# Performance work log

Hardware: AMD Instinct MI355X
Metric: run time of the kernel (lower is better)

Reference implementation:

```python
"""Two layers of a hybrid parallel-head-group backbone for a diffusion / flow-matching generator.

Inputs: x (BATCH, SEQ, D_MODEL) noisy latent tokens on a grid of width GRID_W (row = t // GRID_W,
col = t % GRID_W); c (BATCH, D_MODEL) conditioning vector; ctx (BATCH, CTX_LEN, D_MODEL) context
prefix tokens; c_ctx (D_MODEL,) learned modulation vector for context tokens; per-layer weights
stacked on a leading DEPTH axis. Output: latent stream (BATCH, SEQ, D_MODEL).
Each layer: adaLN-modulated pre-RMSNorm -> one combined input projection whose columns feed three
parallel head groups (differential attention | windowed GQA with sink | bidirectional RG-LRU) ->
concatenation -> one output projection -> gated residual; then adaLN-modulated pre-RMSNorm ->
gated MLP with a depthwise conv over positions -> gated residual.
"""
import math
import jax
import jax.numpy as jnp
from jax import lax
import numpy as np

D_MODEL = 1024
BATCH = 8
SEQ = 4096
DEPTH = 2

GRID_W = 64
CTX_LEN = 256
N_MOD = 6
EPS = 1e-6
NEG_INF = -1e30
ROPE_BASE = 10000.0
BLOCK = 128
DA_HEADS = 4
DA_QK_DIM = 32
DA_V_DIM = 64
HEAD_DIM = 64
SW_HEADS = 6
SW_KV_HEADS = 2
SW_GROUP = SW_HEADS // SW_KV_HEADS
WINDOW = 128
LRU_WIDTH = 384
LRU_BLOCKS = 6
LRU_BLOCK_DIM = LRU_WIDTH // LRU_BLOCKS
LRU_CONV = 4
LRU_C = 8.0
D_MIX = DA_HEADS * DA_V_DIM + SW_HEADS * HEAD_DIM + LRU_WIDTH
IN_SIZES = (DA_HEADS * 2 * DA_QK_DIM, DA_HEADS * 2 * DA_QK_DIM, DA_HEADS * DA_V_DIM,
            SW_HEADS * HEAD_DIM, SW_KV_HEADS * HEAD_DIM, SW_KV_HEADS * HEAD_DIM,
            LRU_WIDTH, LRU_WIDTH)
D_IN = sum(IN_SIZES)
D_FF = 2816
FFN_CONV = 3


F32 = jnp.float32


def rms_norm(x, gain):
    xf = x.astype(F32)
    y = xf * lax.rsqrt(jnp.mean(xf * xf, axis=-1, keepdims=True) + EPS)
    return (y * gain.astype(F32)).astype(x.dtype)


def modulate(h, shift, scale):
    return h * (1 + scale) + shift


def axial_rope_tables(rows, head_dim):
    row = jnp.repeat(jnp.arange(rows, dtype=F32), GRID_W)
    col = jnp.tile(jnp.arange(GRID_W, dtype=F32), rows)
    quarter = head_dim // 4
    inv_freq = ROPE_BASE ** (-jnp.arange(quarter, dtype=F32) / quarter)
    ang = jnp.concatenate([row[:, None] * inv_freq, col[:, None] * inv_freq], axis=-1)
    return jnp.cos(ang), jnp.sin(ang)


def apply_rope(x, cos, sin):
    xf = x.astype(F32)
    half = x.shape[-1] // 2
    x1, x2 = xf[..., :half], xf[..., half:]
    shape = (1, cos.shape[0]) + (1,) * (x.ndim - 3) + (half,)
    cs, sn = cos.reshape(shape), sin.reshape(shape)
    return jnp.concatenate([x1 * cs - x2 * sn, x1 * sn + x2 * cs], axis=-1).astype(x.dtype)


def dwconv(x, w, b, left):
    k_width = w.shape[0]
    t_len = x.shape[1]
    xp = jnp.pad(x, ((0, 0), (left, k_width - 1 - left), (0, 0)))
    out = b
    for k in range(k_width):
        out = out + xp[:, k:k + t_len] * w[k]
    return out


def linear_scan(a, b, h0):
    def combine(l, r):
        return (l[0] * r[0], r[0] * l[1] + r[1])
    a_cum, b_cum = lax.associative_scan(combine, (a, b), axis=1)
    return a_cum * h0[:, None] + b_cum


def da_qkv(aq, ak, av, q_gain, k_gain, rope):
    bsz, t_len = aq.shape[:2]
    q = rms_norm(aq.reshape(bsz, t_len, DA_HEADS, 2, DA_QK_DIM), q_gain)
    k = rms_norm(ak.reshape(bsz, t_len, DA_HEADS, 2, DA_QK_DIM), k_gain)
    v = av.reshape(bsz, t_len, DA_HEADS, DA_V_DIM)
    if rope is not None:
        q = apply_rope(q, rope[0], rope[1])
        k = apply_rope(k, rope[0], rope[1])
    return q, k, v


def diff_attention(q, k, v, qc, kc, vc, lam, lambda_init, sub_gain, ctx_out):
    bsz, n_tok = q.shape[:2]
    scale = DA_QK_DIM ** -0.5

    def attend(qb, keys, vals):
        s = jnp.einsum('bqhmd,bkhmd->bhmqk', qb, keys).astype(F32) * scale
        p = jax.nn.softmax(s, axis=-1)
        w = p[:, :, 0] - lam * p[:, :, 1]
        return jnp.einsum('bhqk,bkhd->bqhd', w.astype(vals.dtype), vals)

    def finish(o):
        return (rms_norm(o, sub_gain) * (1.0 - lambda_init)).reshape(o.shape[0], o.shape[1], -1)

    k_all = jnp.concatenate([kc, k], axis=1)
    v_all = jnp.concatenate([vc, v], axis=1)
    n_blk = n_tok // BLOCK
    qb = q.reshape((bsz, n_blk, BLOCK) + q.shape[2:]).swapaxes(0, 1)
    o = lax.map(lambda blk: attend(blk, k_all, v_all), qb)
    y = finish(o.swapaxes(0, 1).reshape(bsz, n_tok, DA_HEADS, DA_V_DIM))
    yc = finish(attend(qc, kc, vc)) if ctx_out else None
    return y, yc


def sw_qkv(bq, bk, bv, q_gain, k_gain, rope):
    bsz, t_len = bq.shape[:2]
    q = rms_norm(bq.reshape(bsz, t_len, SW_HEADS, HEAD_DIM), q_gain)
    k = rms_norm(bk.reshape(bsz, t_len, SW_KV_HEADS, HEAD_DIM), k_gain)
    v = bv.reshape(bsz, t_len, SW_KV_HEADS, HEAD_DIM)
    if rope is not None:
        q = apply_rope(q, rope[0], rope[1])
        k = apply_rope(k, rope[0], rope[1])
    return q, k, v


def window_attention(q, k, v, qc, kc, vc, sink, ctx_out):
    bsz, n_tok = q.shape[:2]
    n_ctx = kc.shape[1]
    n_blk = n_tok // BLOCK
    scale = HEAD_DIM ** -0.5
    sink_l = sink.astype(F32).reshape(SW_KV_HEADS, SW_GROUP, 1, 1)

    def band(t):
        tp = jnp.pad(t, ((0, 0), (BLOCK, BLOCK), (0, 0), (0, 0)))
        tp = tp.reshape(bsz, n_blk + 2, BLOCK, SW_KV_HEADS, HEAD_DIM)
        bd = jnp.concatenate([tp[:, :-2], tp[:, 1:-1], tp[:, 2:]], axis=2)
        return bd.swapaxes(0, 1)

    kb, vb = band(k), band(v)
    qb = q.reshape(bsz, n_blk, BLOCK, SW_KV_HEADS, SW_GROUP, HEAD_DIM).swapaxes(0, 1)
    qi = jnp.arange(BLOCK)
    kj = jnp.arange(3 * BLOCK) - BLOCK

    def one_block(args):
        n, qblk, kblk, vblk = args
        qpos = n * BLOCK + qi
        kpos = n * BLOCK + kj
        valid = ((jnp.abs(qpos[:, None] - kpos[None, :]) <= WINDOW)
                 & (kpos >= 0)[None, :] & (kpos < n_tok)[None, :])
        s_lat = jnp.einsum('bqkgd,bjkd->bkgqj', qblk, kblk).astype(F32) * scale
        s_lat = jnp.where(valid, s_lat, NEG_INF)
        s_ctx = jnp.einsum('bqkgd,bckd->bkgqc', qblk, kc).astype(F32) * scale
        sink_col = jnp.broadcast_to(sink_l, s_ctx.shape[:-1] + (1,))
        p = jax.nn.softmax(jnp.concatenate([s_ctx, s_lat, sink_col], axis=-1), axis=-1)
        p_ctx = p[..., :n_ctx]
        p_lat = p[..., n_ctx:n_ctx + 3 * BLOCK]
        return (jnp.einsum('bkgqc,bckd->bqkgd', p_ctx.astype(vc.dtype), vc)
                + jnp.einsum('bkgqj,bjkd->bqkgd', p_lat.astype(vblk.dtype), vblk))

    o = lax.map(one_block, (jnp.arange(n_blk), qb, kb, vb))
    y = o.swapaxes(0, 1).reshape(bsz, n_tok, SW_HEADS * HEAD_DIM)
    yc = None
    if ctx_out:
        qcg = qc.reshape(bsz, n_ctx, SW_KV_HEADS, SW_GROUP, HEAD_DIM)
        s = jnp.einsum('bqkgd,bckd->bkgqc', qcg, kc).astype(F32) * scale
        sink_col = jnp.broadcast_to(sink_l, s.shape[:-1] + (1,))
        p = jax.nn.softmax(jnp.concatenate([s, sink_col], axis=-1), axis=-1)[..., :n_ctx]
        yc = jnp.einsum('bkgqc,bckd->bqkgd', p.astype(vc.dtype), vc).reshape(bsz, n_ctx, -1)
    return y, yc


def rglru_gates(xs, conv_w, conv_b, wa, ba, wx, bx, lam_param):
    xc = dwconv(xs, conv_w, conv_b, LRU_CONV - 1)
    xblk = xc.reshape(xc.shape[0], xc.shape[1], LRU_BLOCKS, LRU_BLOCK_DIM)
    r = jax.nn.sigmoid(jnp.einsum('bthi,hij->bthj', xblk, wa).reshape(xc.shape) + ba)
    i = jax.nn.sigmoid(jnp.einsum('bthi,hij->bthj', xblk, wx).reshape(xc.shape) + bx)
    log_a = -LRU_C * r.astype(F32) * jax.nn.softplus(-lam_param.astype(F32))
    a = jnp.exp(log_a)
    b = jnp.sqrt(-jnp.expm1(2.0 * log_a)) * (i * xc).astype(F32)
    return a, b


def rglru_mixer(cx, cg, cxc, cgc, lp, ctx_out):
    bsz = cx.shape[0]
    lat_sum = 0.0
    ctx_sum = 0.0
    for d in range(2):
        flip = (lambda t: t[:, ::-1]) if d == 1 else (lambda t: t)
        params = (lp['lru_conv_w'][d], lp['lru_conv_b'][d], lp['lru_wa'][d], lp['lru_ba'][d],
                  lp['lru_wx'][d], lp['lru_bx'][d], lp['lru_lambda'][d])
        a_c, b_c = rglru_gates(flip(cxc), *params)
        h_c = linear_scan(a_c, b_c, jnp.zeros((bsz, LRU_WIDTH), F32))
        a_l, b_l = rglru_gates(flip(cx), *params)
        h_l = linear_scan(a_l, b_l, h_c[:, -1])
        lat_sum = lat_sum + flip(h_l)
        ctx_sum = ctx_sum + flip(h_c)
    y = (lat_sum * jax.nn.gelu(cg.astype(F32), approximate=True)).astype(cx.dtype)
    yc = (ctx_sum * jax.nn.gelu(cgc.astype(F32), approximate=True)).astype(cxc.dtype) if ctx_out else None
    return y, yc


def conv_ffn(h, lp):
    up = h @ lp['w_up']
    gate, val = jnp.split(up, 2, axis=-1)
    gate = dwconv(gate, lp['ffn_conv_w'], lp['ffn_conv_b'], (FFN_CONV - 1) // 2)
    return (jax.nn.silu(gate) * val) @ lp['w_down']


def hybrid_layer(x, xc, c, c_ctx, lp, lambda_init, rope_a, rope_b, ctx_out):
    mod = jax.nn.silu(c) @ lp['w_mod'] + lp['b_mod']
    mod_c = jax.nn.silu(c_ctx) @ lp['w_mod'] + lp['b_mod']
    sh1, sc1, g1, sh2, sc2, g2 = [m[:, None] for m in jnp.split(mod, N_MOD, axis=-1)]
    sh1c, sc1c, g1c, sh2c, sc2c, g2c = jnp.split(mod_c, N_MOD, axis=-1)

    h = modulate(rms_norm(x, lp['norm1_gain']), sh1, sc1)
    hc = modulate(rms_norm(xc, lp['norm1_gain']), sh1c, sc1c)
    split_pts = np.cumsum(IN_SIZES)[:-1].tolist()
    aq, ak, av, bq, bk, bv, cx, cg = jnp.split(h @ lp['w_in'], split_pts, axis=-1)
    aqc, akc, avc, bqc, bkc, bvc, cxc, cgc = jnp.split(hc @ lp['w_in'], split_pts, axis=-1)

    lam = (jnp.exp(jnp.sum(lp['da_lam_q1'].astype(F32) * lp['da_lam_k1'].astype(F32)))
           - jnp.exp(jnp.sum(lp['da_lam_q2'].astype(F32) * lp['da_lam_k2'].astype(F32)))
           + lambda_init)
    qa, ka, va = da_qkv(aq, ak, av, lp['da_q_gain'], lp['da_k_gain'], rope_a)
    qac, kac, vac = da_qkv(aqc, akc, avc, lp['da_q_gain'], lp['da_k_gain'], None)
    ya, yac = diff_attention(qa, ka, va, qac, kac, vac, lam, lambda_init, lp['da_sub_gain'], ctx_out)

    qb, kb, vb = sw_qkv(bq, bk, bv, lp['sw_q_gain'], lp['sw_k_gain'], rope_b)
    qbc, kbc, vbc = sw_qkv(bqc, bkc, bvc, lp['sw_q_gain'], lp['sw_k_gain'], None)
    yb, ybc = window_attention(qb, kb, vb, qbc, kbc, vbc, lp['sw_sink'], ctx_out)

    yc_, ycc = rglru_mixer(cx, cg, cxc, cgc, lp, ctx_out)

    y = jnp.concatenate([ya, yb, yc_], axis=-1) @ lp['w_out']
    x = x + g1 * y
    x = x + g2 * conv_ffn(modulate(rms_norm(x, lp['norm2_gain']), sh2, sc2), lp)
    if ctx_out:
        yctx = jnp.concatenate([yac, ybc, ycc], axis=-1) @ lp['w_out']
        xc = xc + g1c * yctx
        xc = xc + g2c * conv_ffn(modulate(rms_norm(xc, lp['norm2_gain']), sh2c, sc2c), lp)
    return x, xc


def setup_inputs(seed: int = 0) -> dict:
    key = jax.random.key(seed)
    ks = iter(jax.random.split(key, 40))
    D = D_MODEL

    def nrm(shape, scale):
        return jax.random.normal(next(ks), shape, F32) * scale

    def gain(shape):
        return 1.0 + nrm(shape, 0.02)

    x = nrm((BATCH, SEQ, D), 1.0)
    c = nrm((BATCH, D), 1.0)
    ctx = nrm((BATCH, CTX_LEN, D), 1.0)
    c_ctx = nrm((D,), 1.0)
    w_mod = nrm((DEPTH, D, N_MOD * D), 0.3 * D ** -0.5)
    b_mod = nrm((DEPTH, N_MOD * D), 0.02)
    norm1_gain = gain((DEPTH, D))
    norm2_gain = gain((DEPTH, D))
    w_in = nrm((DEPTH, D, D_IN), D ** -0.5)
    da_q_gain = gain((DEPTH, DA_QK_DIM))
    da_k_gain = gain((DEPTH, DA_QK_DIM))
    da_lam_q1 = nrm((DEPTH, DA_QK_DIM), 0.1)
    da_lam_k1 = nrm((DEPTH, DA_QK_DIM), 0.1)
    da_lam_q2 = nrm((DEPTH, DA_QK_DIM), 0.1)
    da_lam_k2 = nrm((DEPTH, DA_QK_DIM), 0.1)
    da_sub_gain = gain((DEPTH, DA_V_DIM))
    sw_q_gain = gain((DEPTH, HEAD_DIM))
    sw_k_gain = gain((DEPTH, HEAD_DIM))
    sw_sink = nrm((DEPTH, SW_HEADS), 1.0)
    lru_conv_w = nrm((DEPTH, 2, LRU_CONV, LRU_WIDTH), LRU_CONV ** -0.5)
    lru_conv_b = nrm((DEPTH, 2, LRU_WIDTH), 0.02)
    lru_wa = nrm((DEPTH, 2, LRU_BLOCKS, LRU_BLOCK_DIM, LRU_BLOCK_DIM), LRU_BLOCK_DIM ** -0.5)
    lru_ba = nrm((DEPTH, 2, LRU_WIDTH), 0.02)
    lru_wx = nrm((DEPTH, 2, LRU_BLOCKS, LRU_BLOCK_DIM, LRU_BLOCK_DIM), LRU_BLOCK_DIM ** -0.5)
    lru_bx = nrm((DEPTH, 2, LRU_WIDTH), 0.02)
    a_min, a_max = 0.9 ** (1.0 / LRU_C), 0.999 ** (1.0 / LRU_C)
    a = jax.random.uniform(next(ks), (DEPTH, 2, LRU_WIDTH), F32, a_min, a_max)
    lru_lambda = jnp.log(a) - jnp.log1p(-a)
    w_out = nrm((DEPTH, D_MIX, D), D_MIX ** -0.5)
    w_up = nrm((DEPTH, D, 2 * D_FF), D ** -0.5)
    ffn_conv_w = nrm((DEPTH, FFN_CONV, D_FF), FFN_CONV ** -0.5)
    ffn_conv_b = nrm((DEPTH, D_FF), 0.02)
    w_down = nrm((DEPTH, D_FF, D), D_FF ** -0.5)
    return {'x': x, 'c': c, 'ctx': ctx, 'c_ctx': c_ctx, 'w_mod': w_mod, 'b_mod': b_mod,
            'norm1_gain': norm1_gain, 'norm2_gain': norm2_gain, 'w_in': w_in,
            'da_q_gain': da_q_gain, 'da_k_gain': da_k_gain, 'da_lam_q1': da_lam_q1,
            'da_lam_k1': da_lam_k1, 'da_lam_q2': da_lam_q2, 'da_lam_k2': da_lam_k2,
            'da_sub_gain': da_sub_gain, 'sw_q_gain': sw_q_gain, 'sw_k_gain': sw_k_gain,
            'sw_sink': sw_sink, 'lru_conv_w': lru_conv_w, 'lru_conv_b': lru_conv_b,
            'lru_wa': lru_wa, 'lru_ba': lru_ba, 'lru_wx': lru_wx, 'lru_bx': lru_bx,
            'lru_lambda': lru_lambda, 'w_out': w_out, 'w_up': w_up, 'ffn_conv_w': ffn_conv_w,
            'ffn_conv_b': ffn_conv_b, 'w_down': w_down}


def reference(x, c, ctx, c_ctx, w_mod, b_mod, norm1_gain, norm2_gain, w_in, da_q_gain, da_k_gain,
              da_lam_q1, da_lam_k1, da_lam_q2, da_lam_k2, da_sub_gain, sw_q_gain, sw_k_gain,
              sw_sink, lru_conv_w, lru_conv_b, lru_wa, lru_ba, lru_wx, lru_bx, lru_lambda,
              w_out, w_up, ffn_conv_w, ffn_conv_b, w_down):
    n_tok = x.shape[1]
    rows = n_tok // GRID_W
    rope_a = axial_rope_tables(rows, DA_QK_DIM)
    rope_b = axial_rope_tables(rows, HEAD_DIM)
    xc = ctx
    for i in range(DEPTH):
        lp = dict(w_mod=w_mod[i], b_mod=b_mod[i], norm1_gain=norm1_gain[i], norm2_gain=norm2_gain[i],
                  w_in=w_in[i], da_q_gain=da_q_gain[i], da_k_gain=da_k_gain[i],
                  da_lam_q1=da_lam_q1[i], da_lam_k1=da_lam_k1[i], da_lam_q2=da_lam_q2[i],
                  da_lam_k2=da_lam_k2[i], da_sub_gain=da_sub_gain[i], sw_q_gain=sw_q_gain[i],
                  sw_k_gain=sw_k_gain[i], sw_sink=sw_sink[i], lru_conv_w=lru_conv_w[i],
                  lru_conv_b=lru_conv_b[i], lru_wa=lru_wa[i], lru_ba=lru_ba[i], lru_wx=lru_wx[i],
                  lru_bx=lru_bx[i], lru_lambda=lru_lambda[i], w_out=w_out[i], w_up=w_up[i],
                  ffn_conv_w=ffn_conv_w[i], ffn_conv_b=ffn_conv_b[i], w_down=w_down[i])
        lambda_init = 0.8 - 0.6 * math.exp(-0.3 * i)
        x, xc = hybrid_layer(x, xc, c, c_ctx, lp, lambda_init, rope_a, rope_b, i < DEPTH - 1)
    return x
```

## Files before the change

kernel.hip:

```cpp
#include <hip/hip_runtime.h>
#include <hip/hip_cooperative_groups.h>
#include <math.h>
#include <stdint.h>
#include <cstdio>
namespace cg = cooperative_groups;
namespace pg8 {
#define PG8_LAS __attribute__((address_space(3)))
typedef unsigned short bf16_t;
typedef short bf16x8 __attribute__((ext_vector_type(8)));
typedef float f32x4 __attribute__((ext_vector_type(4)));
typedef unsigned u32x4 __attribute__((ext_vector_type(4)));
constexpr int BM = 256, BK = 64, HALF = 128, HTB = HALF * BK * 2  , STAGE_BYTES = 8 * HTB, NXCD = 8, WGM = 8;

__host__ __device__ __forceinline__ int lds_byte(int r, int c) { const int st = (r >> 4) * 2 + (c >> 5), rr = r & 15, cc = c & 31, ob = rr * 64 + cc * 2; return st * 1024 + (ob ^ (((ob >> 9) & 1) << 5)); }
__host__ __device__ __forceinline__ void stage_rc(int b, int& R, int& C) { const int st = b / 1024, sb = b % 1024, swz = sb ^ (((sb >> 9) & 1) << 5); R = (st >> 1) * 16 + swz / 64; C = (st & 1) * 32 + (swz % 64) / 2; }
__host__ __device__ __forceinline__ int perm32(int rho) { const int n = rho >> 4, i = rho & 15; return 8 * (i >> 2) + 4 * n + (i & 3); }

struct Unit { int pm, pn; };
struct Gemm { const bf16_t* A; const bf16_t* Bt; int M, N, K; };

struct StaticOrder {
    int nM, nN, nwg, G, c;
    __host__ __device__ void init(int M, int N, int G_, int c_) { nM = M / BM; nN = N / BM; nwg = nM * nN; G = G_; c = c_; }
    __host__ __device__ bool next(int i, Unit& u) const {
        const long L = (long)i * G + c; if (L >= nwg) return false;
        int wgid = (int)L; { const int q = nwg / NXCD, r = nwg % NXCD, xcd = wgid % NXCD, off = wgid / NXCD; wgid = (xcd < r ? xcd * (q + 1) : r * (q + 1) + (xcd - r) * q) + off; }
        const int nig = WGM * nN, gid = wgid / nig, fm = gid * WGM, gsz = (nM - fm) < WGM ? (nM - fm) : WGM;
        u.pm = fm + ((wgid % nig) % gsz); u.pn = (wgid % nig) / gsz; return true;
    }
    __device__ __forceinline__ void a_ready(const Unit&) const {}
    __device__ __forceinline__ void done(const Unit&) const {}
};


template <class Epi, class Sched, bool ALIGN_EPI = false, bool SP2 = false>
__device__ __forceinline__ void gemm_phase(PG8_LAS unsigned char* lds, const Gemm g, const Sched& S, const Epi& E, const int tid) {
    const int wid = __builtin_amdgcn_readfirstlane(tid >> 6), lane = tid & 63, wr = wid >> 2, wc = wid & 3, fr = lane & 15, fq = lane >> 4;
    const int K = g.K, nt = K / BK;
    unsigned voffA[2], voffB[2];
#pragma unroll
    for (int i = 0; i < 2; ++i) { int R, C; stage_rc(tid * 16 + i * 8192, R, C); const int Rb = Epi::PERM ? ((R & ~31) + perm32(R & 31)) : R;
        voffA[i] = (unsigned)(R * K + C) * 2u; voffB[i] = (unsigned)(Rb * K + C) * 2u; }
    const size_t kstep = (size_t)(BK * 2);
    const size_t hstep = (size_t)HALF * K * 2;
    const size_t tstep = 2 * hstep;
    const unsigned ldsw = (unsigned)wid * 1024u;
    const int aoff = lds_byte(wr * 64 + fr, fq * 8), boff = lds_byte(wc * 32 + fr, fq * 8);
#define PG8_SA(b, h) (((b) * 2 + (h)) * HTB)
#define PG8_SB(b, h) ((4 + (b) * 2 + (h)) * HTB)
#define PG8_STAGE(bufoff, gbase, voff) do { _Pragma("unroll") for (int _i = 0; _i < 2; ++_i) \
        __builtin_amdgcn_global_load_lds((const unsigned*)((const char*)(gbase) + (voff)[_i]), (PG8_LAS unsigned*)(lds + (bufoff) + ldsw + _i * 8192), 16, 0, 0); } while (0)
#define PG8_LDA(dst, b, h) do { _Pragma("unroll") for (int m = 0; m < 4; ++m) _Pragma("unroll") for (int k = 0; k < 2; ++k) dst[m][k] = *(const PG8_LAS bf16x8*)(lds + PG8_SA(b, h) + aoff + m * 2048 + k * 1024); } while (0)
#define PG8_LDB(dst, b, h) do { _Pragma("unroll") for (int n = 0; n < 2; ++n) _Pragma("unroll") for (int k = 0; k < 2; ++k) dst[n][k] = *(const PG8_LAS bf16x8*)(lds + PG8_SB(b, h) + boff + n * 2048 + k * 1024); } while (0)
#define PG8_MMA(ai, bj, At, Bt) do { __builtin_amdgcn_s_setprio(1); _Pragma("unroll") for (int m = 0; m < 4; ++m) _Pragma("unroll") for (int n = 0; n < 2; ++n) _Pragma("unroll") for (int k = 0; k < 2; ++k) \
        acc[ai][bj][m][n] = __builtin_amdgcn_mfma_f32_16x16x32_bf16(Bt[n][k], At[m][k], acc[ai][bj][m][n], 0, 0, 0); __builtin_amdgcn_s_setprio(0); } while (0)
#define PG8_WAIT_V(n) asm volatile("s_waitcnt vmcnt(" #n ")" ::: "memory")
#define PG8_WAIT_L(n) asm volatile("s_waitcnt lgkmcnt(" #n ")" ::: "memory")
#define PG8_BAR __builtin_amdgcn_s_barrier()
#define PG8_SCHED __builtin_amdgcn_sched_barrier(0)
    Unit cur, nxt; int ui = 0;
    if (!S.next(0, cur)) return;
    f32x4 acc[2][2][4][2];
#pragma unroll
    for (int a = 0; a < 2; ++a)
#pragma unroll
        for (int b = 0; b < 2; ++b)
#pragma unroll
            for (int m = 0; m < 4; ++m)
#pragma unroll
                for (int n = 0; n < 2; ++n) acc[a][b][m][n] = (f32x4){0.f, 0.f, 0.f, 0.f};
    bf16x8 At[4][2], B0[2][2], B1[2][2];
    const char* cA = (const char*)g.A + (size_t)cur.pm * tstep; const char* cB = (const char*)g.Bt + (size_t)cur.pn * tstep;
    S.a_ready(cur);
    if constexpr (SP2) {
        PG8_STAGE(PG8_SB(0, 0), cB, voffB); PG8_STAGE(PG8_SB(0, 1), cB + hstep, voffB); PG8_STAGE(PG8_SA(0, 0), cA, voffA); PG8_STAGE(PG8_SA(0, 1), cA + hstep, voffA);
        if (wr == 1) PG8_BAR;
        PG8_WAIT_V(2); PG8_BAR;
        PG8_STAGE(PG8_SB(1, 0), cB + kstep, voffB); PG8_STAGE(PG8_SA(1, 0), cA + kstep, voffA); PG8_STAGE(PG8_SB(1, 1), cB + hstep + kstep, voffB);
        PG8_WAIT_V(6); PG8_BAR;
    } else {
        PG8_STAGE(PG8_SB(0, 0), cB, voffB); PG8_STAGE(PG8_SA(0, 0), cA, voffA); PG8_STAGE(PG8_SB(0, 1), cB + hstep, voffB); PG8_STAGE(PG8_SA(0, 1), cA + hstep, voffA);
        if (wr == 1) PG8_BAR;
        PG8_WAIT_V(4); PG8_BAR;
        PG8_STAGE(PG8_SB(1, 0), cB + kstep, voffB); PG8_STAGE(PG8_SA(1, 0), cA + kstep, voffA); PG8_STAGE(PG8_SB(1, 1), cB + hstep + kstep, voffB);
        PG8_WAIT_V(6); PG8_BAR;
    }
    for (;;) {
        const bool has_next = S.next(ui + 1, nxt);
        const char* nA = has_next ? (const char*)g.A + (size_t)nxt.pm * tstep : cA; const char* nB = has_next ? (const char*)g.Bt + (size_t)nxt.pn * tstep : cB;
        for (int t = 0; t < nt; t += 2) {
            const bool last = (t == nt - 2);
            const char* a1 = cA + (size_t)(t + 1) * kstep;
            const char* a2 = last ? nA : cA + (size_t)(t + 2) * kstep; const char* b2 = last ? nB : cB + (size_t)(t + 2) * kstep;
            const char* a3 = a2 + kstep; const char* b3 = b2 + kstep;
            if (last && has_next) S.a_ready(nxt);
            if constexpr (SP2) {
            PG8_LDB(B0, 0, 0); PG8_LDB(B1, 0, 1); PG8_SCHED; PG8_LDA(At, 0, 0); PG8_STAGE(PG8_SA(1, 1), a1 + hstep, voffA);
            PG8_WAIT_V(8); PG8_WAIT_L(0); PG8_BAR; PG8_MMA(0, 0, At, B0); PG8_MMA(0, 1, At, B1); PG8_BAR; PG8_SCHED;
            PG8_LDA(At, 0, 1); PG8_STAGE(PG8_SB(0, 0), b2, voffB); PG8_STAGE(PG8_SB(0, 1), b2 + hstep, voffB); PG8_STAGE(PG8_SA(0, 0), a2, voffA);
            PG8_WAIT_V(8); PG8_WAIT_L(0); PG8_BAR; PG8_MMA(1, 0, At, B0); PG8_MMA(1, 1, At, B1); PG8_BAR; PG8_SCHED;
            PG8_LDB(B0, 1, 0); PG8_LDB(B1, 1, 1); PG8_SCHED; PG8_LDA(At, 1, 0); PG8_STAGE(PG8_SA(0, 1), a2 + hstep, voffA);
            PG8_WAIT_V(8); PG8_WAIT_L(0); PG8_BAR; PG8_MMA(0, 0, At, B0); PG8_MMA(0, 1, At, B1); PG8_BAR; PG8_SCHED;
            PG8_LDA(At, 1, 1); PG8_STAGE(PG8_SB(1, 0), b3, voffB); PG8_STAGE(PG8_SB(1, 1), b3 + hstep, voffB); PG8_STAGE(PG8_SA(1, 0), a3, voffA);
            PG8_WAIT_V(8); PG8_WAIT_L(0); PG8_BAR; PG8_MMA(1, 0, At, B0); PG8_MMA(1, 1, At, B1); PG8_BAR; PG8_SCHED;
            } else {
            PG8_LDB(B0, 0, 0); PG8_SCHED; PG8_LDA(At, 0, 0); PG8_STAGE(PG8_SA(1, 1), a1 + hstep, voffA);
            PG8_WAIT_L(8); PG8_BAR; PG8_WAIT_L(0); PG8_MMA(0, 0, At, B0); PG8_BAR; PG8_SCHED;
            PG8_LDB(B1, 0, 1); PG8_STAGE(PG8_SB(0, 0), b2, voffB);
            PG8_BAR; PG8_WAIT_L(0); PG8_MMA(0, 1, At, B1); PG8_BAR;
            PG8_LDA(At, 0, 1); PG8_STAGE(PG8_SA(0, 0), a2, voffA);
            PG8_BAR; PG8_WAIT_L(0); PG8_MMA(1, 0, At, B0); PG8_BAR; PG8_SCHED;
            PG8_STAGE(PG8_SB(0, 1), b2 + hstep, voffB);
            PG8_WAIT_V(6); PG8_BAR; PG8_MMA(1, 1, At, B1); PG8_BAR;
            PG8_LDB(B0, 1, 0); PG8_SCHED; PG8_LDA(At, 1, 0); PG8_STAGE(PG8_SA(0, 1), a2 + hstep, voffA);
            PG8_WAIT_L(8); PG8_BAR; PG8_WAIT_L(0); PG8_MMA(0, 0, At, B0); PG8_BAR; PG8_SCHED;
            PG8_LDB(B1, 1, 1); PG8_STAGE(PG8_SB(1, 0), b3, voffB);
            PG8_BAR; PG8_WAIT_L(0); PG8_MMA(0, 1, At, B1); PG8_BAR;
            PG8_LDA(At, 1, 1); PG8_STAGE(PG8_SA(1, 0), a3, voffA);
            PG8_BAR; PG8_WAIT_L(0); PG8_MMA(1, 0, At, B0); PG8_BAR; PG8_SCHED;
            PG8_STAGE(PG8_SB(1, 1), b3 + hstep, voffB);
            PG8_WAIT_V(6); PG8_BAR; PG8_MMA(1, 1, At, B1); PG8_BAR;
            }
        }
        if constexpr (ALIGN_EPI) { if (wr == 0) PG8_BAR; }
        if constexpr (!Epi::AFTER_DRAIN) { E(acc, cur, wr, wc, fr, fq); S.done(cur); }
        if (!has_next) break;
#pragma unroll
        for (int a = 0; a < 2; ++a)
#pragma unroll
            for (int b = 0; b < 2; ++b)
#pragma unroll
                for (int m = 0; m < 4; ++m)
#pragma unroll
                    for (int n = 0; n < 2; ++n) acc[a][b][m][n] = (f32x4){0.f, 0.f, 0.f, 0.f};
        cur = nxt; cA = nA; cB = nB; ++ui;
        if constexpr (ALIGN_EPI) { if (wr == 1) PG8_BAR; }
    }
    PG8_WAIT_V(0);
    if constexpr (!ALIGN_EPI) { if (wr == 0) PG8_BAR; }
    PG8_BAR;
    if constexpr (Epi::AFTER_DRAIN) { E.fused(acc, cur, wr, wc, fr, fq, lds, wid, lane); S.done(cur); }
#undef PG8_SA
#undef PG8_SB
#undef PG8_STAGE
#undef PG8_LDA
#undef PG8_LDB
#undef PG8_MMA
#undef PG8_WAIT_V
#undef PG8_WAIT_L
#undef PG8_BAR
#undef PG8_SCHED
}
}

#ifndef PG8_SP2
#define PG8_SP2 true
#endif

namespace mk {
using pg8::bf16_t; using pg8::f32x4; using pg8::Unit;
#define LAS __attribute__((address_space(3)))
typedef unsigned u32x2 __attribute__((ext_vector_type(2)));
typedef unsigned u32x4 __attribute__((ext_vector_type(4)));
constexpr int D = 1024, NB = 8, T = 4096, C = 256, RB = C + T, MALL = NB * RB, NTILE = MALL / 256, TPB = RB / 256  ;
constexpr int DIN = 2176, DINP = 2304, DMIX = 1024, DFF = 2816, NMOD = 6, LW = 384;
constexpr float EPS = 1e-6f, LOG2E = 1.4426950408889634f;
constexpr float QSA = 0.17677669529663687f * LOG2E, QSB = 0.125f * LOG2E;
constexpr int O_AQ = 0, O_AK = 256, O_AV = 512, O_BQ = 768, O_BK = 1152, O_BV = 1280, O_CX = 1408, O_CG = 1792;
constexpr int NWAVES = 8, NTHREADS = 512;
constexpr size_t MiB = 1u << 20;
constexpr size_t WS_CTL = 0;
constexpr size_t WS_WIN = 1 * MiB;
constexpr size_t WS_WOUT = 10 * MiB;
constexpr size_t WS_WUP = 14 * MiB;
constexpr size_t WS_WDN = 36 * MiB;
constexpr size_t WS_MOD = 47 * MiB;
constexpr size_t WS_BIAS1 = WS_MOD + 512 * 1024;
constexpr size_t WS_BIAS2 = WS_BIAS1 + 256 * 1024;
constexpr size_t WS_TAB = WS_BIAS2 + 512 * 1024;
constexpr size_t WS_TAB64 = WS_TAB + 4096, WS_PAR = WS_TAB64 + 8192;
constexpr int PAR_STRIDE = 512, PR_GQ32 = 0, PR_GK32 = 32, PR_GQ64 = 64, PR_GK64 = 128, PR_SUBG = 192, PR_SINK = 256, PR_LAM = 272, PR_MA = 273, PR_MB = 274, PR_LI = 275;
constexpr size_t WS_GAIN = WS_PAR + 8192;
constexpr size_t WS_FFNP = WS_GAIN + 16384;
constexpr size_t WS_SS1 = 49 * MiB;
constexpr size_t WS_SS2 = WS_SS1 + 3 * MiB;
constexpr size_t WS_LRU = 55 * MiB;
constexpr size_t WS_XC = 56 * MiB;
constexpr size_t WS_SIDE = 64 * MiB;
constexpr size_t WS_VN = 73 * MiB;
constexpr size_t WS_P = 141 * MiB;
constexpr size_t WS_Y = 294 * MiB;
constexpr size_t WS_U = WS_P;
constexpr size_t WS_END = 362 * MiB;
static_assert(WS_FFNP + 2 * 4 * DFF * 4 <= WS_SS1 && WS_SS2 + (size_t)MALL * 64 <= WS_LRU && WS_SIDE + (size_t)NTILE * 6 * DFF * 4 <= WS_VN && WS_U + (size_t)MALL * DFF * 2 <= WS_END && WS_P + (size_t)MALL * DINP * 2 <= WS_Y && WS_Y + (size_t)MALL * D * 2 <= WS_END && WS_VN + (size_t)MALL * D * 2 <= WS_P, "ws map");
constexpr int LDS_BYTES = 147456;

__device__ __forceinline__ unsigned f2bf(float f) { unsigned u = __builtin_bit_cast(unsigned, f); return (u + 0x7fffu + ((u >> 16) & 1u)) >> 16; }
__device__ __forceinline__ unsigned pk2(float lo, float hi) { return f2bf(lo) | (f2bf(hi) << 16); }
__device__ __forceinline__ float bf2f(unsigned short h) { return __builtin_bit_cast(float, (unsigned)h << 16); }
__device__ __forceinline__ float sigmoidf_(float x) { return 1.f / (1.f + __expf(-x)); }
__device__ __forceinline__ float siluf_(float x) { return x * sigmoidf_(x); }
#define LDS_WAIT() asm volatile("s_waitcnt lgkmcnt(0)" ::: "memory")

struct Frame {
    LAS unsigned char* lds;
    int tid, lane, wave, vcu, G, bid;
    const float* const* inp; int zero; float* out; unsigned char* ws;
    __device__ __forceinline__ const float* in_(int k) const { return inp[k + zero]; }
};

__device__ __forceinline__ int map_in(int n) {
    const int tile = n >> 8, lc = n & 255;
    if (tile <= 1) { const int s = lc >> 5, bj = (lc >> 4) & 1, q = lc & 15; return (tile << 8) + 128 * bj + 32 * (s >> 1) + 16 * (s & 1) + q; }
    if (tile == 3 || tile == 4) { const int z = lc >> 6, bj = (lc >> 5) & 1, q = lc & 31; return (tile << 8) + 128 * bj + 32 * z + q; }
    return n;
}
__device__ __forceinline__ int map_up(int n) { if (n < DFF) return 256 * (n >> 7) + (n & 127); const int c = n - DFF; return 256 * (c >> 7) + 128 + (c & 127); }

template <int MAP> __device__ __forceinline__ void transpose_item(const float* __restrict__ W, int K, int N, bf16_t* __restrict__ WT, LAS float* scr, int item, int lane) {
    const int nblk = N / 32, kb = item / nblk, nb = item % nblk, k0 = 64 * kb, n0 = 32 * nb;
#pragma unroll 8
    for (int i = 0; i < 32; ++i) { const int kk = 2 * i + (lane >> 5); scr[kk * 33 + (lane & 31)] = W[(size_t)(k0 + kk) * N + n0 + (lane & 31)]; }
    LDS_WAIT(); asm volatile("" ::: "memory");
    const int c = lane & 7;
#pragma unroll
    for (int j = 0; j < 4; ++j) { const int n = (lane >> 3) + 8 * j; const LAS float* s = scr + (8 * c) * 33 + n;
        u32x4 o; o.x = pk2(s[0 * 33], s[1 * 33]); o.y = pk2(s[2 * 33], s[3 * 33]); o.z = pk2(s[4 * 33], s[5 * 33]); o.w = pk2(s[6 * 33], s[7 * 33]);
        const int nl = n0 + n; const int row = MAP == 1 ? map_in(nl) : (MAP == 2 ? map_up(nl) : nl);
        *(u32x4*)(WT + (size_t)row * K + k0 + 8 * c) = o; }
    LDS_WAIT(); asm volatile("" ::: "memory");
}

__device__ __forceinline__ void gemv9_item(Frame& F, LAS float* vecs, LAS float* red, const float* __restrict__ W, int ldw, int n0, float* __restrict__ out, int ldo, const float* __restrict__ addb) {
    float acc[9];
#pragma unroll
    for (int v = 0; v < 9; ++v) acc[v] = 0.f;
    const int kb = F.wave * 128;
#pragma unroll 2
    for (int k = 0; k < 128; k += 4) {
        float w[4];
#pragma unroll
        for (int i = 0; i < 4; ++i) w[i] = W[(size_t)(kb + k + i) * ldw + n0 + F.lane];
#pragma unroll
        for (int v = 0; v < 9; ++v) { const f32x4 x = *(const LAS f32x4*)(vecs + v * 1024 + kb + k); acc[v] += x[0] * w[0] + x[1] * w[1] + x[2] * w[2] + x[3] * w[3]; }
    }
#pragma unroll
    for (int v = 0; v < 9; ++v) red[(F.wave * 9 + v) * 64 + F.lane] = acc[v];
    __syncthreads();
    for (int e = F.tid; e < 9 * 64; e += NTHREADS) { const int v = e >> 6, ln = e & 63; float s = 0.f;
#pragma unroll
        for (int w8 = 0; w8 < 8; ++w8) s += red[(w8 * 9 + v) * 64 + ln];
        out[(size_t)v * ldo + n0 + ln] = s + (addb ? addb[n0 + ln] : 0.f); }
    __syncthreads();
}

__device__ const float INVF16[16] = {1.000000000e+00f, 5.623413324e-01f, 3.162277639e-01f, 1.778279394e-01f, 1.000000015e-01f, 5.623413250e-02f, 3.162277490e-02f, 1.778279431e-02f,
                                     9.999999776e-03f, 5.623413250e-03f, 3.162277630e-03f, 1.778279431e-03f, 1.000000047e-03f, 5.623413017e-04f, 3.162277571e-04f, 1.778279402e-04f};
__device__ __forceinline__ void phase_p0a(Frame& F) {
    const float* w_in = F.in_(8); const float* w_out = F.in_(26); const float* w_up = F.in_(27); const float* w_down = F.in_(30);
    bf16_t* WIN = (bf16_t*)(F.ws + WS_WIN); bf16_t* WOUT = (bf16_t*)(F.ws + WS_WOUT); bf16_t* WUP = (bf16_t*)(F.ws + WS_WUP); bf16_t* WDN = (bf16_t*)(F.ws + WS_WDN);
    LAS float* scr = (LAS float*)(F.lds + F.wave * 16384);
    const int gw = F.vcu * NWAVES + F.wave, NGW = F.G * NWAVES;
    constexpr int I_IN = 16 * (DIN / 32), I_OUT = 16 * 32, I_UP = 16 * (2 * DFF / 32), I_DN = (DFF / 64) * 32, I_L = I_IN + I_OUT + I_UP + I_DN;
    for (int it = gw; it < 2 * I_L; it += NGW) {
        const int l = it / I_L; int r = it % I_L;
        if (r < I_IN) { transpose_item<1>(w_in + (size_t)l * D * DIN, D, DIN, WIN + (size_t)l * DINP * D, scr, r, F.lane); continue; } r -= I_IN;
        if (r < I_OUT) { transpose_item<0>(w_out + (size_t)l * DMIX * D, DMIX, D, WOUT + (size_t)l * D * DMIX, scr, r, F.lane); continue; } r -= I_OUT;
        if (r < I_UP) { transpose_item<2>(w_up + (size_t)l * D * 2 * DFF, D, 2 * DFF, WUP + (size_t)l * 2 * DFF * D, scr, r, F.lane); continue; } r -= I_UP;
        transpose_item<0>(w_down + (size_t)l * DFF * D, DFF, D, WDN + (size_t)l * D * DFF, scr, r, F.lane);
    }
    { const int gt = F.vcu * NTHREADS + F.tid, NGT = F.G * NTHREADS; constexpr int PER = (DINP - DIN) * D * 2 / 16;
      for (int e = gt; e < 2 * PER; e += NGT) { const int l = e / PER, o = e % PER; *(u32x4*)((unsigned char*)(WIN + ((size_t)l * DINP + DIN) * D) + (size_t)o * 16) = (u32x4){0u, 0u, 0u, 0u}; } }
    __syncthreads();
    LAS float* vecs = (LAS float*)F.lds; LAS float* red = vecs + 9 * 1024;
    const float* cvec = F.in_(1); const float* cctx = F.in_(3); const float* w_mod = F.in_(4); const float* b_mod = F.in_(5);
    float* MOD = (float*)(F.ws + WS_MOD);
    bool staged = false;
    for (int item = F.bid; item < 2 * 96; item += F.G) {
        if (!staged) { for (int e = F.tid; e < 9 * 1024; e += NTHREADS) { const int v = e >> 10, k = e & 1023; vecs[e] = siluf_(v < 8 ? cvec[v * D + k] : cctx[k]); } __syncthreads(); staged = true; }
        const int l = item / 96, n0 = (item % 96) * 64;
        gemv9_item(F, vecs, red, w_mod + (size_t)l * D * NMOD * D, NMOD * D, n0, MOD + (size_t)l * 9 * NMOD * D, NMOD * D, b_mod + (size_t)l * NMOD * D);
    }
    if (F.bid == F.G - 1) {
        float* tab32 = (float*)(F.ws + WS_TAB); float* tab64 = (float*)(F.ws + WS_TAB64);
        for (int idx = F.tid; idx < 64 * 8 + 64 * 16; idx += NTHREADS) {
            int quarter, pos, fi; float* dst;
            if (idx < 64 * 8) { quarter = 8; pos = idx / 8; fi = idx % 8; dst = tab32 + idx * 2; }
            else { const int j = idx - 64 * 8; quarter = 16; pos = j / 16; fi = j % 16; dst = tab64 + j * 2; }
            const float invf = INVF16[fi * (16 / quarter)];
            const float x = (float)pos * invf;
            const float kf = rintf(x * 0.636619772f); const int kq = (int)kf;
            float r = fmaf(-kf, 1.5703125f, x); r = fmaf(-kf, 4.837512969970703125e-4f, r); r = fmaf(-kf, 7.54978995489188216e-8f, r);
            const float r2 = r * r;
            const float sp = r + r * r2 * (-1.6666654611e-1f + r2 * (8.3321608736e-3f + r2 * (-1.9515295891e-4f)));
            const float cp = 1.0f - 0.5f * r2 + r2 * r2 * (4.166664568298827e-2f + r2 * (-1.388731625493765e-3f + r2 * 2.443315711809948e-5f));
            const int qd = kq & 3;
            const float sv = qd == 0 ? sp : (qd == 1 ? cp : (qd == 2 ? -sp : -cp)), cv = qd == 0 ? cp : (qd == 1 ? -sp : (qd == 2 ? -cp : sp));
            dst[0] = cv; dst[1] = sv;
        }
        float* par = (float*)(F.ws + WS_PAR);
        for (int e = F.tid; e < 2 * 262; e += NTHREADS) { const int l = e / 262, i = e % 262; float v;
            if (i < 32) v = F.in_(9)[l * 32 + i]; else if (i < 64) v = F.in_(10)[l * 32 + i - 32]; else if (i < 128) v = F.in_(16)[l * 64 + i - 64]; else if (i < 192) v = F.in_(17)[l * 64 + i - 128];
            else if (i < 256) v = F.in_(15)[l * 64 + i - 192]; else v = F.in_(18)[l * 6 + i - 256];
            par[l * PAR_STRIDE + i] = v; }
        { float* gn = (float*)(F.ws + WS_GAIN); for (int e = F.tid; e < 4 * D; e += NTHREADS) gn[e] = e < 2 * D ? F.in_(6)[e] : F.in_(7)[e - 2 * D];
          float* fp = (float*)(F.ws + WS_FFNP); for (int e = F.tid; e < 2 * 4 * DFF; e += NTHREADS) { const int l = e / (4 * DFF), i = e % (4 * DFF); fp[e] = i < 3 * DFF ? F.in_(28)[(size_t)l * 3 * DFF + i] : F.in_(29)[(size_t)l * DFF + i - 3 * DFF]; } }
        if (F.tid < 2) {
            const int l = F.tid; const float li = 0.8f - 0.6f * expf(-0.3f * (float)l);
            const float* lq1 = F.in_(11) + l * 32; const float* lk1 = F.in_(12) + l * 32; const float* lq2 = F.in_(13) + l * 32; const float* lk2 = F.in_(14) + l * 32;
            float s1 = 0.f, s2 = 0.f; for (int i = 0; i < 32; ++i) { s1 += lq1[i] * lk1[i]; s2 += lq2[i] * lk2[i]; }
            float mq = 0.f, mk_ = 0.f; for (int i = 0; i < 32; ++i) { mq = fmaxf(mq, fabsf(F.in_(9)[l * 32 + i])); mk_ = fmaxf(mk_, fabsf(F.in_(10)[l * 32 + i])); }
            float nq = 0.f, nk = 0.f; for (int i = 0; i < 64; ++i) { nq = fmaxf(nq, fabsf(F.in_(16)[l * 64 + i])); nk = fmaxf(nk, fabsf(F.in_(17)[l * 64 + i])); }
            float mb = QSB * 64.f * nq * nk; for (int i = 0; i < 6; ++i) mb = fmaxf(mb, F.in_(18)[l * 6 + i] * LOG2E);
            par[l * PAR_STRIDE + PR_LAM] = expf(s1) - expf(s2) + li; par[l * PAR_STRIDE + PR_MA] = QSA * 32.f * mq * mk_; par[l * PAR_STRIDE + PR_MB] = mb; par[l * PAR_STRIDE + PR_LI] = li;
        }
    }
}

__device__ __forceinline__ void phase_p0b(Frame& F) {
    LAS float* vecs = (LAS float*)F.lds; LAS float* red = vecs + 9 * 1024;
    const float* MOD = (const float*)(F.ws + WS_MOD); float* B1 = (float*)(F.ws + WS_BIAS1); float* B2 = (float*)(F.ws + WS_BIAS2);
    const float* w_in = F.in_(8); const float* w_up = F.in_(27);
    constexpr int I1 = DIN / 64, I2 = 2 * DFF / 64, IL = I1 + I2;
    for (int item = F.bid; item < 2 * IL; item += F.G) {
        const int l = item / IL; int r = item % IL; const bool is1 = r < I1; if (!is1) r -= I1;
        __syncthreads();
        for (int e = F.tid; e < 9 * 1024; e += NTHREADS) { const int v = e >> 10, k = e & 1023; vecs[e] = MOD[((size_t)l * 9 + v) * NMOD * D + (is1 ? 0 : 3) * D + k]; }
        __syncthreads();
        if (is1) gemv9_item(F, vecs, red, w_in + (size_t)l * D * DIN, DIN, r * 64, B1 + (size_t)l * 9 * DINP, DINP, nullptr);
        else gemv9_item(F, vecs, red, w_up + (size_t)l * D * 2 * DFF, 2 * DFF, r * 64, B2 + (size_t)l * 9 * 2 * DFF, 2 * DFF, nullptr);
    }
    { const int gt = F.vcu * NTHREADS + F.tid; if (gt < 2 * 9 * (DINP - DIN)) { const int lv = gt / (DINP - DIN), n = gt % (DINP - DIN); B1[(size_t)lv * DINP + DIN + n] = 0.f; } }
    const float* x = F.in_(0); const float* ctx = F.in_(2); const float* g1 = F.in_(6);
    bf16_t* VN = (bf16_t*)(F.ws + WS_VN); float* SS1 = (float*)(F.ws + WS_SS1);
    const int gw = F.vcu * NWAVES + F.wave, NGW = F.G * NWAVES;
    for (int g = gw; g < MALL; g += NGW) {
        const int b = g / RB, r = g % RB; const int v = r < C ? 8 : b;
        const float* src = r < C ? ctx + ((size_t)b * C + r) * D : x + ((size_t)b * T + (r - C)) * D;
        const float* sc = MOD + ((size_t)0 * 9 + v) * NMOD * D + 1 * D;
        float s = 0.f;
#pragma unroll
        for (int j = 0; j < 4; ++j) { const int n = 4 * F.lane + 256 * j; const f32x4 xv = *(const f32x4*)(src + n); const f32x4 gv = *(const f32x4*)(g1 + n); const f32x4 sv = *(const f32x4*)(sc + n);
            s += xv[0] * xv[0] + xv[1] * xv[1] + xv[2] * xv[2] + xv[3] * xv[3];
            u32x2 o; o.x = pk2(xv[0] * gv[0] * (1.f + sv[0]), xv[1] * gv[1] * (1.f + sv[1])); o.y = pk2(xv[2] * gv[2] * (1.f + sv[2]), xv[3] * gv[3] * (1.f + sv[3]));
            *(u32x2*)(VN + (size_t)g * D + n) = o; }
#pragma unroll
        for (int o = 1; o < 64; o <<= 1) s += __shfl_xor(s, o);
        if (F.lane == 0) *(f32x4*)(SS1 + (size_t)g * 4) = (f32x4){s, 0.f, 0.f, 0.f};
    }
}

struct Order {
    pg8::StaticOrder so; int latent_only;
    __device__ __forceinline__ void init(int nMt, int N, int G, int c, int lat) { so.init(nMt * 256, N, G, c); latent_only = lat; }
    __device__ __forceinline__ bool next(int i, Unit& u) const { if (!so.next(i, u)) return false; if (latent_only) u.pm = (u.pm >> 4) * TPB + 1 + (u.pm & 15); return true; }
    __device__ __forceinline__ void a_ready(const Unit&) const {}
    __device__ __forceinline__ void done(const Unit&) const {}
};

struct EpiIn {
    static constexpr bool PERM = false, AFTER_DRAIN = false;
    unsigned char* ws; int l;
    __device__ __forceinline__ void operator()(const f32x4 (&acc)[2][2][4][2], const Unit& u, int wr, int wc, int fr, int fq) const {
        { const int ln = (int)__builtin_amdgcn_mbcnt_hi(~0u, __builtin_amdgcn_mbcnt_lo(~0u, 0u)); fr = ln & 15; fq = ln >> 4; asm volatile("" : "+v"(fr), "+v"(fq)); }
        bf16_t* P = (bf16_t*)(ws + WS_P); const float* SS = (const float*)(ws + WS_SS1); const float* bias = (const float*)(ws + WS_BIAS1) + (size_t)l * 9 * DINP;
        const float* tab32 = (const float*)(ws + WS_TAB); const float* tab64 = (const float*)(ws + WS_TAB64); const float* par = (const float*)(ws + WS_PAR) + l * PAR_STRIDE;
        const float* gq32 = par + PR_GQ32; const float* gk32 = par + PR_GK32; const float* gq64 = par + PR_GQ64; const float* gk64 = par + PR_GK64;
        const int b = u.pm / TPB, j = u.pm % TPB; const bool lat = j != 0; const float* bia = bias + (size_t)(lat ? b : 8) * DINP;
        const int pn = u.pn;
#pragma unroll
        for (int ai = 0; ai < 2; ++ai)
#pragma unroll
            for (int m = 0; m < 4; ++m) {
                const int rloc = ai * 128 + wr * 64 + m * 16 + fr; const size_t g = (size_t)u.pm * 256 + rloc;
                const f32x4 s4 = *(const f32x4*)(SS + g * 4);
                const float rs = 1.0f / sqrtf((s4[0] + s4[1] + s4[2] + s4[3]) * (1.0f / D) + EPS);
                const int t = (j - 1) * 256 + rloc; const int prow = t >> 6, pcol = t & 63;
                bf16_t* prow_p = P + g * DINP;
                if (pn <= 1) {
                    const float* gain = pn == 0 ? gq32 : gk32;
                    const f32x4 g1 = *(const f32x4*)(gain + 4 * fq), g2 = *(const f32x4*)(gain + 16 + 4 * fq);
                    const int pos = fq < 2 ? prow : pcol; const float* tb = tab32 + (pos * 8 + 4 * (fq & 1)) * 2;
#pragma unroll
                    for (int n = 0; n < 2; ++n) {
                        const int col = 256 * pn + 32 * (2 * wc + n) + 4 * fq;
                        f32x4 x1 = acc[ai][0][m][n] * rs + *(const f32x4*)(bia + col), x2 = acc[ai][1][m][n] * rs + *(const f32x4*)(bia + col + 16);
                        float ss = x1[0] * x1[0] + x1[1] * x1[1] + x1[2] * x1[2] + x1[3] * x1[3] + x2[0] * x2[0] + x2[1] * x2[1] + x2[2] * x2[2] + x2[3] * x2[3];
                        ss += __shfl_xor(ss, 16); ss += __shfl_xor(ss, 32);
                        const float ri = 1.0f / sqrtf(ss * (1.0f / 32.f) + EPS);
                        x1 = x1 * ri * g1; x2 = x2 * ri * g2;
                        if (lat) { const f32x4 c01 = *(const f32x4*)(tb), c23 = *(const f32x4*)(tb + 4);
                            const f32x4 cs = (f32x4){c01[0], c01[2], c23[0], c23[2]}, sn = (f32x4){c01[1], c01[3], c23[1], c23[3]};
                            const f32x4 y1 = x1 * cs - x2 * sn, y2 = x1 * sn + x2 * cs; x1 = y1; x2 = y2; }
                        if (pn == 0) { x1 = x1 * QSA; x2 = x2 * QSA; }
                        u32x2 o1, o2; o1.x = pk2(x1[0], x1[1]); o1.y = pk2(x1[2], x1[3]); o2.x = pk2(x2[0], x2[1]); o2.y = pk2(x2[2], x2[3]);
                        *(u32x2*)(prow_p + col) = o1; *(u32x2*)(prow_p + col + 16) = o2;
                    }
                } else if (pn == 3 || pn == 4) {
                    const bool isq = pn == 3 || wc < 2; const float* gain = isq ? gq64 : gk64;
                    const int colb = 256 * pn + 64 * wc;
                    f32x4 xa[2], xb[2]; float ss = 0.f;
#pragma unroll
                    for (int n = 0; n < 2; ++n) { xa[n] = acc[ai][0][m][n] * rs + *(const f32x4*)(bia + colb + 16 * n + 4 * fq); xb[n] = acc[ai][1][m][n] * rs + *(const f32x4*)(bia + colb + 32 + 16 * n + 4 * fq);
                        ss += xa[n][0] * xa[n][0] + xa[n][1] * xa[n][1] + xa[n][2] * xa[n][2] + xa[n][3] * xa[n][3] + xb[n][0] * xb[n][0] + xb[n][1] * xb[n][1] + xb[n][2] * xb[n][2] + xb[n][3] * xb[n][3]; }
                    ss += __shfl_xor(ss, 16); ss += __shfl_xor(ss, 32);
                    const float ri = 1.0f / sqrtf(ss * (1.0f / 64.f) + EPS);
#pragma unroll
                    for (int n = 0; n < 2; ++n) {
                        f32x4 x1 = xa[n] * ri * *(const f32x4*)(gain + 16 * n + 4 * fq), x2 = xb[n] * ri * *(const f32x4*)(gain + 32 + 16 * n + 4 * fq);
                        if (lat) { const float* tb = tab64 + ((n == 0 ? prow : pcol) * 16 + 4 * fq) * 2; const f32x4 c01 = *(const f32x4*)(tb), c23 = *(const f32x4*)(tb + 4);
                            const f32x4 cs = (f32x4){c01[0], c01[2], c23[0], c23[2]}, sn = (f32x4){c01[1], c01[3], c23[1], c23[3]};
                            const f32x4 y1 = x1 * cs - x2 * sn, y2 = x1 * sn + x2 * cs; x1 = y1; x2 = y2; }
                        if (isq) { x1 = x1 * QSB; x2 = x2 * QSB; }
                        u32x2 o1, o2; o1.x = pk2(x1[0], x1[1]); o1.y = pk2(x1[2], x1[3]); o2.x = pk2(x2[0], x2[1]); o2.y = pk2(x2[2], x2[3]);
                        *(u32x2*)(prow_p + colb + 16 * n + 4 * fq) = o1; *(u32x2*)(prow_p + colb + 32 + 16 * n + 4 * fq) = o2;
                    }
                } else {
#pragma unroll
                    for (int bj = 0; bj < 2; ++bj)
#pragma unroll
                        for (int n = 0; n < 2; ++n) { const int col = 256 * pn + 128 * bj + 32 * wc + 16 * n + 4 * fq;
                            if (col < DIN) { const f32x4 x1 = acc[ai][bj][m][n] * rs + *(const f32x4*)(bia + col); u32x2 o; o.x = pk2(x1[0], x1[1]); o.y = pk2(x1[2], x1[3]); *(u32x2*)(prow_p + col) = o; } }
                }
            }
    }
};

__device__ __forceinline__ void phase_p1(Frame& F, int l) {
    pg8::Gemm g{(const bf16_t*)(F.ws + WS_VN), (const bf16_t*)(F.ws + WS_WIN) + (size_t)l * DINP * D, MALL, DINP, D};
    Order S; S.init(NTILE, DINP, F.G, (int)F.bid, 0);
    EpiIn E{F.ws, l};
    pg8::gemm_phase<EpiIn, Order, true, true>(F.lds, g, S, E, F.tid);
}
struct EpiRes {
    static constexpr bool PERM = false, AFTER_DRAIN = false;
    unsigned char* ws; const float* xin; const float* ctxin; float* out; LAS float* red; int l, kind;
    __device__ __forceinline__ void operator()(const f32x4 (&acc)[2][2][4][2], const Unit& u, int wr, int wc, int fr, int fq) const {
        { const int ln = (int)__builtin_amdgcn_mbcnt_hi(~0u, __builtin_amdgcn_mbcnt_lo(~0u, 0u)); fr = ln & 15; fq = ln >> 4; asm volatile("" : "+v"(fr), "+v"(fq)); }
        const float* MOD = (const float*)(ws + WS_MOD);
        const int b = u.pm / TPB, j = u.pm % TPB; const bool lat = j != 0; const int v = lat ? b : 8;
        const float* gate = MOD + ((size_t)l * 9 + v) * NMOD * D + (kind == 0 ? 2 : 5) * D;
        const bool do_vn = kind == 0 || l == 0;
        const float* scp = kind == 0 ? MOD + ((size_t)l * 9 + v) * NMOD * D + 4 * D : MOD + ((size_t)(l + 1) * 9 + v) * NMOD * D + 1 * D;
        const float* gainp = (const float*)(ws + WS_GAIN) + (kind == 0 ? (2 + l) : (l + 1)) * D;
        float* SSd = (float*)(ws + (kind == 0 ? WS_SS2 : WS_SS1));
        bf16_t* VN = (bf16_t*)(ws + WS_VN); float* XC = (float*)(ws + WS_XC);
        const bool first = kind == 0 && l == 0;
        const float* srcb = lat ? (first ? xin : out) + (size_t)b * T * D : (first ? ctxin : XC) + (size_t)b * C * D;
        float* dstb = lat ? out + (size_t)b * T * D : XC + (size_t)b * C * D;
        const int rbase = lat ? (j - 1) * 256 : 0;
#pragma unroll
        for (int ai = 0; ai < 2; ++ai)
#pragma unroll
            for (int m = 0; m < 4; ++m) {
                const int rloc = ai * 128 + wr * 64 + m * 16 + fr; const size_t g = (size_t)u.pm * 256 + rloc; const size_t ro = (size_t)(rbase + rloc) * D;
                float ss = 0.f;
#pragma unroll
                for (int bj = 0; bj < 2; ++bj)
#pragma unroll
                    for (int n = 0; n < 2; ++n) { const int c = 256 * u.pn + 128 * bj + 32 * wc + 16 * n + 4 * fq;
                        const f32x4 xo = *(const f32x4*)(srcb + ro + c); const f32x4 gt = *(const f32x4*)(gate + c);
                        const f32x4 x = xo + gt * acc[ai][bj][m][n];
                        *(f32x4*)(dstb + ro + c) = x;
                        if (do_vn) { const f32x4 gn = *(const f32x4*)(gainp + c); const f32x4 sc = *(const f32x4*)(scp + c); const f32x4 vn = x * gn * (sc + 1.0f);
                            u32x2 o; o.x = pk2(vn[0], vn[1]); o.y = pk2(vn[2], vn[3]); *(u32x2*)(VN + g * D + c) = o;
                            ss += x[0] * x[0] + x[1] * x[1] + x[2] * x[2] + x[3] * x[3]; } }
                if (do_vn) { ss += __shfl_xor(ss, 16); ss += __shfl_xor(ss, 32); if (fq == 0) red[wc * 256 + rloc] = ss; }
            }
        if (do_vn) {
            asm volatile("s_waitcnt lgkmcnt(0)" ::: "memory"); __builtin_amdgcn_s_barrier(); asm volatile("" ::: "memory");
            const int tid = 64 * (4 * wr + wc) + 16 * fq + fr;
            if (tid < 256) SSd[((size_t)u.pm * 256 + tid) * 4 + u.pn] = (red[tid] + red[256 + tid]) + (red[512 + tid] + red[768 + tid]);
        }
    }
};

struct EpiUp {
    static constexpr bool PERM = false, AFTER_DRAIN = false;
    unsigned char* ws; LAS float* ex; int l;
    __device__ __forceinline__ void operator()(const f32x4 (&acc)[2][2][4][2], const Unit& u, int wr, int wc, int fr, int fq) const {
        { const int ln = (int)__builtin_amdgcn_mbcnt_hi(~0u, __builtin_amdgcn_mbcnt_lo(~0u, 0u)); fr = ln & 15; fq = ln >> 4; asm volatile("" : "+v"(fr), "+v"(fq)); }
        const float* SS = (const float*)(ws + WS_SS2); const float* ffp = (const float*)(ws + WS_FFNP) + (size_t)l * 4 * DFF;
        const int b = u.pm / TPB, j = u.pm % TPB; const int v = j != 0 ? b : 8;
        const float* bia = (const float*)(ws + WS_BIAS2) + ((size_t)l * 9 + v) * 2 * DFF;
        bf16_t* U = (bf16_t*)(ws + WS_U); float* SIDE = (float*)(ws + WS_SIDE) + (size_t)u.pm * 6 * DFF;
        const int lane = fr + 16 * fq;
        float rsv[2][4];
#pragma unroll
        for (int ai = 0; ai < 2; ++ai)
#pragma unroll
            for (int m = 0; m < 4; ++m) { const size_t g = (size_t)u.pm * 256 + ai * 128 + wr * 64 + m * 16 + fr; const f32x4 s4 = *(const f32x4*)(SS + g * 4);
                rsv[ai][m] = 1.0f / sqrtf((s4[0] + s4[1] + s4[2] + s4[3]) * (1.0f / D) + EPS); }
#pragma unroll
        for (int ai = 0; ai < 2; ++ai)
#pragma unroll
            for (int n = 0; n < 2; ++n) { const int q = 2 * ai + wr; const int cc = 32 * wc + 16 * n + 4 * fq; const f32x4 b4 = *(const f32x4*)(bia + 128 * u.pn + cc);
                if (fr == 0) *(LAS f32x4*)(ex + (q * 2 + 0) * 128 + cc) = acc[ai][0][0][n] * rsv[ai][0] + b4;
                if (fr == 15) *(LAS f32x4*)(ex + (q * 2 + 1) * 128 + cc) = acc[ai][0][3][n] * rsv[ai][3] + b4; }
        asm volatile("s_waitcnt lgkmcnt(0)" ::: "memory"); __builtin_amdgcn_s_barrier(); asm volatile("" ::: "memory");
        const int srcp = (lane & 48) | ((fr + 15) & 15), srcn = (lane & 48) | ((fr + 1) & 15);
#pragma unroll
        for (int ai = 0; ai < 2; ++ai) {
            const int q = 2 * ai + wr;
#pragma unroll
            for (int n = 0; n < 2; ++n) {
                const int cc = 32 * wc + 16 * n + 4 * fq; const int ch = 128 * u.pn + cc;
                const f32x4 b4 = *(const f32x4*)(bia + ch), bv4 = *(const f32x4*)(bia + DFF + ch);
                const f32x4 w0 = *(const f32x4*)(ffp + ch), w1 = *(const f32x4*)(ffp + DFF + ch), w2 = *(const f32x4*)(ffp + 2 * DFF + ch), fb = *(const f32x4*)(ffp + 3 * DFF + ch);
                f32x4 pb = (f32x4){0.f, 0.f, 0.f, 0.f}, nb = pb;
                if (q > 0) pb = *(const LAS f32x4*)(ex + ((q - 1) * 2 + 1) * 128 + cc);
                if (q < 3) nb = *(const LAS f32x4*)(ex + ((q + 1) * 2 + 0) * 128 + cc);
                f32x4 Gm[4];
#pragma unroll
                for (int m = 0; m < 4; ++m) Gm[m] = acc[ai][0][m][n] * rsv[ai][m] + b4;
#pragma unroll
                for (int m = 0; m < 4; ++m) {
                    const f32x4 sp = (fr == 15 && m > 0) ? Gm[m > 0 ? m - 1 : 0] : Gm[m], sn = (fr == 0 && m < 3) ? Gm[m < 3 ? m + 1 : 3] : Gm[m];
                    f32x4 prev, next;
#pragma unroll
                    for (int e = 0; e < 4; ++e) { prev[e] = __shfl(sp[e], srcp, 64); next[e] = __shfl(sn[e], srcn, 64); }
                    if (m == 0 && fr == 0) prev = pb;
                    if (m == 3 && fr == 15) next = nb;
                    const f32x4 pre = fb + w0 * prev + w1 * Gm[m] + w2 * next;
                    const f32x4 val = acc[ai][1][m][n] * rsv[ai][m] + bv4;
                    f32x4 uu;
#pragma unroll
                    for (int e = 0; e < 4; ++e) uu[e] = pre[e] / (1.0f + __expf(-pre[e])) * val[e];
                    const int rloc = ai * 128 + wr * 64 + m * 16 + fr; const size_t g = (size_t)u.pm * 256 + rloc;
                    u32x2 o; o.x = pk2(uu[0], uu[1]); o.y = pk2(uu[2], uu[3]); *(u32x2*)(U + g * DFF + ch) = o;
                    if (rloc == 0) { *(f32x4*)(SIDE + 0 * DFF + ch) = pre; *(f32x4*)(SIDE + 1 * DFF + ch) = val; *(f32x4*)(SIDE + 2 * DFF + ch) = Gm[m]; }
                    if (rloc == 255) { *(f32x4*)(SIDE + 3 * DFF + ch) = pre; *(f32x4*)(SIDE + 4 * DFF + ch) = val; *(f32x4*)(SIDE + 5 * DFF + ch) = Gm[m]; }
                }
                asm volatile("" ::: "memory");
            }
        }
        asm volatile("s_waitcnt lgkmcnt(0)" ::: "memory"); __builtin_amdgcn_s_barrier(); asm volatile("" ::: "memory");
    }
};

__device__ __forceinline__ void phase_p3(Frame& F, int l) {
    pg8::Gemm g{(const bf16_t*)(F.ws + WS_Y), (const bf16_t*)(F.ws + WS_WOUT) + (size_t)l * D * DMIX, MALL, D, DMIX};
    Order S; S.init(l == 0 ? NTILE : NB * 16, D, F.G, F.bid, l == 0 ? 0 : 1);
    EpiRes E{F.ws, F.in_(0), F.in_(2), F.out, (LAS float*)(F.lds + 131072 + 4096), l, 0};
    pg8::gemm_phase<EpiRes, Order, true, true>(F.lds, g, S, E, F.tid);
}
__device__ __forceinline__ void phase_p4(Frame& F, int l) {
    pg8::Gemm g{(const bf16_t*)(F.ws + WS_VN), (const bf16_t*)(F.ws + WS_WUP) + (size_t)l * 2 * DFF * D, MALL, 2 * DFF, D};
    Order S; S.init(l == 0 ? NTILE : NB * 16, 2 * DFF, F.G, F.bid, l == 0 ? 0 : 1);
    EpiUp E{F.ws, (LAS float*)(F.lds + 131072), l};
    pg8::gemm_phase<EpiUp, Order, true, true>(F.lds, g, S, E, F.tid);
}
__device__ __forceinline__ void phase_p5(Frame& F, int l) {
    Order S; S.init(l == 0 ? NTILE : NB * 16, D, F.G, F.bid, l == 0 ? 0 : 1);
    { const float* SIDE = (const float*)(F.ws + WS_SIDE); const float* ffp = (const float*)(F.ws + WS_FFNP) + (size_t)l * 4 * DFF; bf16_t* U = (bf16_t*)(F.ws + WS_U);
      Unit u;
      for (int i = 0; S.next(i, u); ++i) { const int pm = u.pm, j = pm % TPB;
          for (int ch = F.tid; ch < DFF; ch += NTHREADS) {
              if (j >= 2) { const float pre = SIDE[((size_t)pm * 6 + 0) * DFF + ch] + ffp[ch] * SIDE[((size_t)(pm - 1) * 6 + 5) * DFF + ch];
                  U[(size_t)pm * 256 * DFF + ch] = (bf16_t)f2bf(pre / (1.0f + __expf(-pre)) * SIDE[((size_t)pm * 6 + 1) * DFF + ch]); }
              if (j >= 1 && j <= 15) { const float pre = SIDE[((size_t)pm * 6 + 3) * DFF + ch] + ffp[2 * DFF + ch] * SIDE[((size_t)(pm + 1) * 6 + 2) * DFF + ch];
                  U[((size_t)pm * 256 + 255) * DFF + ch] = (bf16_t)f2bf(pre / (1.0f + __expf(-pre)) * SIDE[((size_t)pm * 6 + 4) * DFF + ch]); }
          } }
      asm volatile("s_waitcnt vmcnt(0)" ::: "memory"); __syncthreads(); }
    pg8::Gemm g{(const bf16_t*)(F.ws + WS_U), (const bf16_t*)(F.ws + WS_WDN) + (size_t)l * D * DFF, MALL, D, DFF};
    EpiRes E{F.ws, F.in_(0), F.in_(2), F.out, (LAS float*)(F.lds + 131072 + 4096), l, 1};
    pg8::gemm_phase<EpiRes, Order, true, true>(F.lds, g, S, E, F.tid);
}
typedef short bf16x8 __attribute__((ext_vector_type(8)));
typedef short s16x4 __attribute__((ext_vector_type(4)));
typedef float f32x16 __attribute__((ext_vector_type(16)));
typedef float f32x2_t __attribute__((ext_vector_type(2))); typedef __bf16 bf16x2_t __attribute__((ext_vector_type(2)));
__device__ __forceinline__ unsigned cvtpk(float lo, float hi) { f32x2_t v = {lo, hi}; bf16x2_t b = __builtin_convertvector(v, bf16x2_t); return __builtin_bit_cast(unsigned, b); }
__device__ __forceinline__ int crow(int r, int hi) { return (r & 3) + 8 * (r >> 2) + 4 * hi; }
typedef short v4i16_t __attribute__((ext_vector_type(4)));
__device__ __forceinline__ s16x4 vtr(const LAS unsigned char* p) { return __builtin_bit_cast(s16x4, __builtin_amdgcn_ds_read_tr16_b64_v4i16((LAS v4i16_t*)p)); }

constexpr int ATT_KV_BYTES = 8192;
__device__ __forceinline__ void att_stage(const bf16_t* Krow0, const bf16_t* Vrow0, LAS unsigned char* kbuf, LAS unsigned char* vbuf, int wave, int lane) {
    const bf16_t* ks = Krow0 + (size_t)lane * DINP + wave * 8;
    const bf16_t* vs = Vrow0 + (size_t)(16 * (wave & 3) + (lane >> 2)) * DINP + (wave >> 2) * 32 + (lane & 3) * 8;
    __builtin_amdgcn_global_load_lds((const unsigned*)ks, (LAS unsigned*)(kbuf + wave * 1024), 16, 0, 0);
    __builtin_amdgcn_global_load_lds((const unsigned*)vs, (LAS unsigned*)(vbuf + wave * 1024), 16, 0, 0);
}
template <int NK> __device__ __forceinline__ f32x16 att_qk(const LAS unsigned char* kbuf, int d0, int kh, const bf16x8* qr, f32x16 cinit, int r32, int hi) {
    f32x16 s = cinit;
#pragma unroll
    for (int i = 0; i < NK; ++i) { const bf16x8 kf = *(const LAS bf16x8*)(kbuf + (2 * (d0 + i) + hi) * 1024 + (kh * 32 + r32) * 16); s = __builtin_amdgcn_mfma_f32_32x32x16_bf16(kf, qr[i], s, 0, 0, 0); }
    return s;
}
__device__ __forceinline__ bf16x8 att_vfrag(const LAS unsigned char* vbuf, int dh, int ks, int lane, int hi) {
    const LAS unsigned char* p = vbuf + (dh * 4 + ks) * 1024 + ((lane >> 4) & 1) * 32 + (lane & 3) * 8 + (4 * hi + ((lane & 15) >> 2)) * 64;
    const s16x4 lo = vtr(p), hh = vtr(p + 512);
    return (bf16x8){lo[0], lo[1], lo[2], lo[3], hh[0], hh[1], hh[2], hh[3]};
}
__device__ __forceinline__ float half_swap_sum(float v) { return v + __shfl_xor(v, 32); }

__device__ __forceinline__ void da_unit(Frame& F, int l, int b, int h, int q0, int nkeys) {
    int lane_ = (int)__builtin_amdgcn_mbcnt_hi(~0u, __builtin_amdgcn_mbcnt_lo(~0u, 0u)); asm volatile("" : "+v"(lane_));
    const int lane = lane_, wave = F.wave, r32 = lane & 31, hi = lane >> 5;
    const bf16_t* P = (const bf16_t*)(F.ws + WS_P) + (size_t)b * RB * DINP;
    const float* par = (const float*)(F.ws + WS_PAR) + l * PAR_STRIDE;
    LAS unsigned char* kb0 = F.lds; LAS unsigned char* vb0 = F.lds + 2 * ATT_KV_BYTES;
    LAS float* wsf = (LAS float*)(F.lds + 4 * ATT_KV_BYTES) + wave * 128;
    const bf16_t* Kp = P + O_AK + h * 64; const bf16_t* Vp = P + O_AV + h * 64;
    const int NT = nkeys / 64;
    att_stage(Kp, Vp, kb0, vb0, wave, lane);
    bf16x8 qr[4];
#pragma unroll
    for (int d0 = 0; d0 < 4; ++d0) qr[d0] = *(const bf16x8*)(P + (size_t)(q0 + wave * 32 + r32) * DINP + O_AQ + h * 64 + d0 * 16 + hi * 8);
    const float negM = -par[PR_MA];
    f32x16 cinit;
#pragma unroll
    for (int r = 0; r < 16; ++r) cinit[r] = negM;
    f32x16 o[2][2];
#pragma unroll
    for (int m = 0; m < 2; ++m)
#pragma unroll
        for (int dh = 0; dh < 2; ++dh)
#pragma unroll
            for (int r = 0; r < 16; ++r) o[m][dh][r] = 0.f;
    float lsum[2] = {0.f, 0.f};
    asm volatile("s_waitcnt vmcnt(0)" ::: "memory"); __syncthreads();
    for (int t = 0; t < NT; ++t) {
        const int cur = t & 1;
        if (t + 1 < NT) att_stage(Kp + (size_t)(t + 1) * 64 * DINP, Vp + (size_t)(t + 1) * 64 * DINP, kb0 + (cur ^ 1) * ATT_KV_BYTES, vb0 + (cur ^ 1) * ATT_KV_BYTES, wave, lane);
        const LAS unsigned char* kb = kb0 + cur * ATT_KV_BYTES; const LAS unsigned char* vb = vb0 + cur * ATT_KV_BYTES;
        unsigned pw[2][4][4];
#pragma unroll
        for (int m = 0; m < 2; ++m)
#pragma unroll
            for (int kh = 0; kh < 2; ++kh) {
                f32x16 s = att_qk<2>(kb, 2 * m, kh, qr + 2 * m, cinit, r32, hi);
                float acc = 0.f;
#pragma unroll
                for (int r = 0; r < 16; ++r) { s[r] = __builtin_amdgcn_exp2f(s[r]); acc += s[r]; }
                lsum[m] += acc;
#pragma unroll
                for (int i = 0; i < 4; ++i) { pw[m][2 * kh][i] = cvtpk(s[2 * i], s[2 * i + 1]); pw[m][2 * kh + 1][i] = cvtpk(s[8 + 2 * i], s[8 + 2 * i + 1]); }
                __builtin_amdgcn_sched_barrier(0);
            }
#pragma unroll
        for (int dh = 0; dh < 2; ++dh)
#pragma unroll
            for (int ks = 0; ks < 4; ++ks) {
                const bf16x8 vf = att_vfrag(vb, dh, ks, lane, hi);
#pragma unroll
                for (int m = 0; m < 2; ++m) { const u32x4 pa = (u32x4){pw[m][ks][0], pw[m][ks][1], pw[m][ks][2], pw[m][ks][3]};
                    o[m][dh] = __builtin_amdgcn_mfma_f32_32x32x16_bf16(__builtin_bit_cast(bf16x8, pa), vf, o[m][dh], 0, 0, 0); }
            }
        asm volatile("s_waitcnt vmcnt(0)" ::: "memory"); __syncthreads();
    }
    const float lam = par[PR_LAM], li = par[PR_LI];
    lsum[0] = half_swap_sum(lsum[0]); lsum[1] = half_swap_sum(lsum[1]);
    if (hi == 0) { wsf[r32] = 1.0f / lsum[0]; wsf[32 + r32] = lam / lsum[1]; }
    LDS_WAIT();
    float ss[16];
#pragma unroll
    for (int r = 0; r < 16; ++r) { const int row = crow(r, hi); const float i0 = wsf[row], i1 = wsf[32 + row];
        float sq = 0.f;
#pragma unroll
        for (int dh = 0; dh < 2; ++dh) { const float v = o[0][dh][r] * i0 - o[1][dh][r] * i1; o[0][dh][r] = v; sq += v * v; }
        ss[r] = sq; }
#pragma unroll
    for (int sh = 1; sh < 32; sh <<= 1)
#pragma unroll
        for (int r = 0; r < 16; ++r) ss[r] += __shfl_xor(ss[r], sh);
    bf16_t* Y = (bf16_t*)(F.ws + WS_Y) + ((size_t)b * RB + q0 + wave * 32) * D + h * 64;
#pragma unroll
    for (int dh = 0; dh < 2; ++dh) { const float gsc = par[PR_SUBG + 32 * dh + r32] * (1.0f - li);
#pragma unroll
        for (int r = 0; r < 16; ++r) { const float rs = 1.0f / sqrtf(ss[r] * (1.0f / 64.f) + EPS);
            Y[(size_t)crow(r, hi) * D + 32 * dh + r32] = (bf16_t)f2bf(o[0][dh][r] * rs * gsc); } }
    __syncthreads();
}

__device__ __forceinline__ void sw_unit(Frame& F, int l, int b, int kv, int q0, int g) {
    int lane_ = (int)__builtin_amdgcn_mbcnt_hi(~0u, __builtin_amdgcn_mbcnt_lo(~0u, 0u)); asm volatile("" : "+v"(lane_));
    const int lane = lane_, wave = F.wave, r32 = lane & 31, hi = lane >> 5;
    const bf16_t* P = (const bf16_t*)(F.ws + WS_P) + (size_t)b * RB * DINP;
    const float* par = (const float*)(F.ws + WS_PAR) + l * PAR_STRIDE;
    LAS unsigned char* kb0 = F.lds; LAS unsigned char* vb0 = F.lds + 2 * ATT_KV_BYTES;
    LAS float* wsf = (LAS float*)(F.lds + 4 * ATT_KV_BYTES) + wave * 128;
    const bf16_t* Kp = P + O_BK + kv * 64; const bf16_t* Vp = P + O_BV + kv * 64;
    const bool lat = q0 != 0;
    const int pos0 = q0 - C;
    const int band_lo = lat ? (pos0 - 128 < 0 ? 0 : pos0 - 128) : 0, band_hi = lat ? (pos0 + 384 > T ? T : pos0 + 384) : 0;
    const int NT = 4 + (band_hi - band_lo) / 64;
    const int qpos = pos0 + wave * 32 + r32;
    att_stage(Kp, Vp, kb0, vb0, wave, lane);
    bf16x8 qr[4];
#pragma unroll
    for (int d0 = 0; d0 < 4; ++d0) qr[d0] = *(const bf16x8*)(P + (size_t)(q0 + wave * 32 + r32) * DINP + O_BQ + (kv * 3 + g) * 64 + d0 * 16 + hi * 8);
    const float negM = -par[PR_MB];
    f32x16 cinit;
#pragma unroll
    for (int r = 0; r < 16; ++r) cinit[r] = negM;
    f32x16 o[2];
    float lsum = hi == 0 ? __builtin_amdgcn_exp2f(par[PR_SINK + kv * 3 + g] * LOG2E + negM) : 0.f;
#pragma unroll
    for (int dh = 0; dh < 2; ++dh)
#pragma unroll
        for (int r = 0; r < 16; ++r) o[dh][r] = 0.f;
    asm volatile("s_waitcnt vmcnt(0)" ::: "memory"); __syncthreads();
    for (int t = 0; t < NT; ++t) {
        const int cur = t & 1;
        if (t + 1 < NT) { const int nr = (t + 1 < 4) ? (t + 1) * 64 : C + band_lo + (t + 1 - 4) * 64;
            att_stage(Kp + (size_t)nr * DINP, Vp + (size_t)nr * DINP, kb0 + (cur ^ 1) * ATT_KV_BYTES, vb0 + (cur ^ 1) * ATT_KV_BYTES, wave, lane); }
        const LAS unsigned char* kb = kb0 + cur * ATT_KV_BYTES; const LAS unsigned char* vb = vb0 + cur * ATT_KV_BYTES;
        const int kpos0 = band_lo + (t - 4) * 64;
        const int wlo = pos0 + wave * 32 - 128, whi = pos0 + wave * 32 + 31 + 128;
        const bool band = t >= 4;
        const bool active = !band || (kpos0 + 63 >= wlo && kpos0 <= whi);
        if (active) {
            const bool need_mask = band && (kpos0 < wlo + 31 || kpos0 + 63 > whi - 31);
            {
                unsigned pw[4][4];
#pragma unroll
                for (int kh = 0; kh < 2; ++kh) {
                    f32x16 s = att_qk<4>(kb, 0, kh, qr, cinit, r32, hi);
                    float acc = 0.f;
#pragma unroll
                    for (int r = 0; r < 16; ++r) { float p = __builtin_amdgcn_exp2f(s[r]);
                        if (need_mask) { const int d = qpos - (kpos0 + kh * 32 + crow(r, hi)); p = (d > 128 || d < -128) ? 0.f : p; }
                        s[r] = p; acc += p; }
                    lsum += acc;
#pragma unroll
                    for (int i = 0; i < 4; ++i) { pw[2 * kh][i] = cvtpk(s[2 * i], s[2 * i + 1]); pw[2 * kh + 1][i] = cvtpk(s[8 + 2 * i], s[8 + 2 * i + 1]); }
                }
#pragma unroll
                for (int dh = 0; dh < 2; ++dh)
#pragma unroll
                    for (int ks = 0; ks < 4; ++ks) { const bf16x8 vf = att_vfrag(vb, dh, ks, lane, hi); const u32x4 pa = (u32x4){pw[ks][0], pw[ks][1], pw[ks][2], pw[ks][3]};
                        o[dh] = __builtin_amdgcn_mfma_f32_32x32x16_bf16(__builtin_bit_cast(bf16x8, pa), vf, o[dh], 0, 0, 0); }
            }
        }
        asm volatile("s_waitcnt vmcnt(0)" ::: "memory"); __syncthreads();
    }
    { const float lt = half_swap_sum(lsum); if (hi == 0) wsf[r32] = 1.0f / lt; }
    LDS_WAIT();
    bf16_t* Y = (bf16_t*)(F.ws + WS_Y) + ((size_t)b * RB + q0 + wave * 32) * D + 256 + kv * 192;
#pragma unroll
    for (int r = 0; r < 16; ++r) { const int row = crow(r, hi); const float il = wsf[row];
#pragma unroll
        for (int dh = 0; dh < 2; ++dh) Y[(size_t)row * D + g * 64 + 32 * dh + r32] = (bf16_t)f2bf(o[dh][r] * il); }
    __syncthreads();
}

constexpr int LRU_XS = 0, LRU_XCB = 67584, LRU_WT = LRU_XCB + 32768, LRU_EXC = LRU_WT + 16384, LRU_HIN = LRU_EXC + 4096;
__device__ __forceinline__ void lru_item(Frame& F, int l, int pm, int hb, int stage) {
    int lane_ = (int)__builtin_amdgcn_mbcnt_hi(~0u, __builtin_amdgcn_mbcnt_lo(~0u, 0u)); asm volatile("" : "+v"(lane_));
    const int lane = lane_, wave = F.wave, tid = wave * 64 + lane, r32 = lane & 31, hi = lane >> 5;
    const int b = pm / TPB, j = pm % TPB; const int L = j == 0 ? C : T, t0 = j == 0 ? 0 : (j - 1) * 256;
    const bf16_t* P = (const bf16_t*)(F.ws + WS_P) + (size_t)pm * 256 * DINP;
    LAS float* XS = (LAS float*)(F.lds + LRU_XS); LAS unsigned short* XCb = (LAS unsigned short*)(F.lds + LRU_XCB); LAS unsigned short* WT = (LAS unsigned short*)(F.lds + LRU_WT);
    LAS float* EXC = (LAS float*)(F.lds + LRU_EXC); LAS float* HIN = (LAS float*)(F.lds + LRU_HIN);
    float* SUM = (float*)(F.ws + WS_LRU);
    for (int e = tid; e < 262 * 8; e += NTHREADS) { const int row = e >> 3, cc = e & 7; const int rl = row - 3, tt = t0 + rl;
        f32x4 lo = (f32x4){0.f, 0.f, 0.f, 0.f}, hh = lo;
        if (tt >= 0 && tt < L) { const u32x4 v = *(const u32x4*)(P + (ptrdiff_t)rl * DINP + O_CX + 64 * hb + 8 * cc);
            lo = (f32x4){__builtin_bit_cast(float, v.x << 16), __builtin_bit_cast(float, v.x & 0xffff0000u), __builtin_bit_cast(float, v.y << 16), __builtin_bit_cast(float, v.y & 0xffff0000u)};
            hh = (f32x4){__builtin_bit_cast(float, v.z << 16), __builtin_bit_cast(float, v.z & 0xffff0000u), __builtin_bit_cast(float, v.w << 16), __builtin_bit_cast(float, v.w & 0xffff0000u)}; }
        *(LAS f32x4*)(XS + row * 64 + 8 * cc) = lo; *(LAS f32x4*)(XS + row * 64 + 8 * cc + 4) = hh; }
    if (stage == 1 && tid < 128) { const int d = tid >> 6, ch = tid & 63; const int pm0 = b * TPB; float h = 0.f;
        if (d == 0) { for (int jj = 0; jj < j; ++jj) { const float* s = SUM + (((size_t)(pm0 + jj) * 2 + 0) * LW + 64 * hb + ch) * 2; h = s[0] * h + s[1]; } }
        else if (j != 0) { { const float* s = SUM + (((size_t)pm0 * 2 + 1) * LW + 64 * hb + ch) * 2; h = s[1]; }
            for (int jj = 16; jj > j; --jj) { const float* s = SUM + (((size_t)(pm0 + jj) * 2 + 1) * LW + 64 * hb + ch) * 2; h = s[0] * h + s[1]; } }
        HIN[tid] = h; }
    f32x16 Hf[2];
#pragma unroll
    for (int d = 0; d < 2; ++d) {
        __syncthreads();
        const float* cw = F.in_(19) + ((size_t)(l * 2 + d) * 4) * LW + 64 * hb; const float* cb = F.in_(20) + (size_t)(l * 2 + d) * LW + 64 * hb;
        { const float* wa = F.in_(21) + (size_t)((l * 2 + d) * 6 + hb) * 4096; const float* wx = F.in_(23) + (size_t)((l * 2 + d) * 6 + hb) * 4096;
          for (int e = tid; e < 8192; e += NTHREADS) { const int which = e >> 12, i = (e >> 6) & 63, o = e & 63; WT[(which * 64 + o) * 64 + i] = (unsigned short)f2bf((which ? wx : wa)[i * 64 + o]); } }
        { const int c = tid & 63; const float w0 = cw[0 * LW + c], w1 = cw[1 * LW + c], w2 = cw[2 * LW + c], w3 = cw[3 * LW + c], bb = cb[c];
          for (int i = 0; i < 32; ++i) { const int rl = (tid >> 6) + 8 * i; const LAS float* x = XS + (rl + 3) * 64 + c;
              const float v = d == 0 ? bb + w0 * x[-3 * 64] + w1 * x[-2 * 64] + w2 * x[-1 * 64] + w3 * x[0] : bb + w0 * x[3 * 64] + w1 * x[2 * 64] + w2 * x[1 * 64] + w3 * x[0];
              XCb[rl * 64 + c] = (unsigned short)f2bf(v); } }
        __syncthreads();
        f32x16 acc[4];
#pragma unroll
        for (int nt = 0; nt < 4; ++nt)
#pragma unroll
            for (int r = 0; r < 16; ++r) acc[nt][r] = 0.f;
#pragma unroll
        for (int ks = 0; ks < 4; ++ks) { const bf16x8 af = *(const LAS bf16x8*)((const LAS unsigned char*)XCb + (wave * 32 + r32) * 128 + (16 * ks + 8 * hi) * 2);
#pragma unroll
            for (int nt = 0; nt < 4; ++nt) { const bf16x8 bf = *(const LAS bf16x8*)((const LAS unsigned char*)WT + (32 * nt + r32) * 128 + (16 * ks + 8 * hi) * 2);
                acc[nt] = __builtin_amdgcn_mfma_f32_32x32x16_bf16(af, bf, acc[nt], 0, 0, 0); } }
#pragma unroll
        for (int chh = 0; chh < 2; ++chh) { const int ch = 32 * chh + r32; const int gch = (l * 2 + d) * LW + 64 * hb + ch;
            const float ba = F.in_(22)[gch], bx = F.in_(24)[gch], lp = F.in_(25)[gch];
            const float sp = lp > 0.f ? log1pf(__expf(-lp)) : -lp + log1pf(__expf(lp));
            const float w0 = cw[0 * LW + ch], w1 = cw[1 * LW + ch], w2 = cw[2 * LW + ch], w3 = cw[3 * LW + ch], bb = cb[ch];
#pragma unroll
            for (int r = 0; r < 16; ++r) { const int rl = wave * 32 + crow(r, hi); const LAS float* x = XS + (rl + 3) * 64 + ch;
                const float xc = d == 0 ? bb + w0 * x[-3 * 64] + w1 * x[-2 * 64] + w2 * x[-1 * 64] + w3 * x[0] : bb + w0 * x[3 * 64] + w1 * x[2 * 64] + w2 * x[1 * 64] + w3 * x[0];
                const float rg = 1.0f / (1.0f + __expf(-(acc[chh][r] + ba))), ig = 1.0f / (1.0f + __expf(-(acc[2 + chh][r] + bx)));
                const float av = __expf(-8.0f * rg * sp);
                acc[chh][r] = av; acc[2 + chh][r] = sqrtf(fmaxf(1.0f - av * av, 0.f)) * (ig * xc); } }
#pragma unroll
        for (int chh = 0; chh < 2; ++chh) {
            float sA[4], sB[4], pA[4], pB[4];
#pragma unroll
            for (int q = 0; q < 4; ++q) { float A_ = 1.f, B_ = 0.f;
#pragma unroll
                for (int e = 0; e < 4; ++e) { const int r = 4 * q + (d == 0 ? e : 3 - e); B_ = acc[chh][r] * B_ + acc[2 + chh][r]; A_ *= acc[chh][r]; }
                sA[q] = A_; sB[q] = B_; }
#pragma unroll
            for (int q = 0; q < 4; ++q) { pA[q] = __shfl_xor(sA[q], 32); pB[q] = __shfl_xor(sB[q], 32); }
            float blkA = 1.f, blkH = 0.f;
#pragma unroll
            for (int k = 0; k < 8; ++k) { const int s = d == 0 ? k : 7 - k; const int q = s >> 1; const bool own = (s & 1) == hi;
                const float A_ = own ? sA[q] : pA[q], B_ = own ? sB[q] : pB[q]; blkH = A_ * blkH + B_; blkA *= A_; }
            if (hi == 0) { EXC[(wave * 64 + 32 * chh + r32) * 2] = blkA; EXC[(wave * 64 + 32 * chh + r32) * 2 + 1] = blkH; }
        }
        LDS_WAIT(); __syncthreads();
#pragma unroll
        for (int chh = 0; chh < 2; ++chh) { const int ch = 32 * chh + r32;
            float h = stage == 1 ? HIN[d * 64 + ch] : 0.f;
            float totA = 1.f, totH = 0.f;
#pragma unroll
            for (int k = 0; k < 8; ++k) { const int w = d == 0 ? k : 7 - k; const float A_ = EXC[(w * 64 + ch) * 2], H_ = EXC[(w * 64 + ch) * 2 + 1];
                const bool before = d == 0 ? (w < wave) : (w > wave);
                if (before) h = A_ * h + H_;
                totH = A_ * totH + H_; totA *= A_; }
            if (stage == 0) { if (wave == 0 && hi == 0) { float* s = SUM + (((size_t)pm * 2 + d) * LW + 64 * hb + ch) * 2; s[0] = totA; s[1] = totH; } }
            else {
                float sA[4], sB[4], pA[4], pB[4];
#pragma unroll
                for (int q = 0; q < 4; ++q) { float A_ = 1.f, B_ = 0.f;
#pragma unroll
                    for (int e = 0; e < 4; ++e) { const int r = 4 * q + (d == 0 ? e : 3 - e); B_ = acc[chh][r] * B_ + acc[2 + chh][r]; A_ *= acc[chh][r]; }
                    sA[q] = A_; sB[q] = B_; }
#pragma unroll
                for (int q = 0; q < 4; ++q) { pA[q] = __shfl_xor(sA[q], 32); pB[q] = __shfl_xor(sB[q], 32); }
                float hq[4];
#pragma unroll
                for (int k = 0; k < 8; ++k) { const int s = d == 0 ? k : 7 - k; const int q = s >> 1; const bool own = (s & 1) == hi;
                    if (own) hq[q] = h;
                    const float A_ = own ? sA[q] : pA[q], B_ = own ? sB[q] : pB[q]; h = A_ * h + B_; }
#pragma unroll
                for (int q = 0; q < 4; ++q) { float hh = hq[q];
#pragma unroll
                    for (int e = 0; e < 4; ++e) { const int r = 4 * q + (d == 0 ? e : 3 - e); hh = acc[chh][r] * hh + acc[2 + chh][r]; acc[2 + chh][r] = hh; } }
                if (d == 0) Hf[chh] = acc[2 + chh];
                else {
                    bf16_t* Y = (bf16_t*)(F.ws + WS_Y) + (size_t)pm * 256 * D + 640 + 64 * hb + ch;
#pragma unroll
                    for (int r = 0; r < 16; ++r) { const int rl = wave * 32 + crow(r, hi);
                        const float g = bf2f(P[(size_t)rl * DINP + O_CG + 64 * hb + ch]);
                        const float u = 0.7978845608028654f * (g + 0.044715f * g * g * g);
                        const float ge = g / (1.0f + __expf(-2.0f * u));
                        Y[(size_t)rl * D] = (bf16_t)f2bf((Hf[chh][r] + acc[2 + chh][r]) * ge); }
                }
            }
        }
    }
    __syncthreads();
}

__device__ __forceinline__ void unit_map16(const Frame& F, int u, int& gi, int& sub) {
    if (F.G == 256) { const int bid = u & 255, rnd = u >> 8, x = bid & 7, k = bid >> 3; gi = rnd * 16 + 2 * x + (k >> 4); sub = k & 15; }
    else { gi = u >> 4; sub = u & 15; }
}
__device__ __forceinline__ void phase_p2a(Frame& F, int l) {
    for (int it = F.bid; it < NTILE * 6; it += F.G) lru_item(F, l, it / 6, it % 6, 0);
    for (int u = F.bid; u < NB * 2 * 16; u += F.G) { int gi, pb; unit_map16(F, u, gi, pb); for (int g = 0; g < 3; ++g) sw_unit(F, l, gi >> 1, gi & 1, C + pb * 256, g); }
    if (l == 0) for (int u = F.bid; u < NB * 2; u += F.G) for (int g = 0; g < 3; ++g) sw_unit(F, l, u >> 1, u & 1, 0, g);
}
__device__ __forceinline__ void phase_p2b(Frame& F, int l) {
    for (int it = F.bid; it < NTILE * 6; it += F.G) { const int pm = it / 6; if (l == 1 && pm % TPB == 0) continue; lru_item(F, l, pm, it % 6, 1); }
    for (int u = F.bid; u < NB * 4 * 16; u += F.G) { int gi, qb; unit_map16(F, u, gi, qb); da_unit(F, l, gi >> 2, gi & 3, C + qb * 256, RB); }
    if (l == 0) for (int u = F.bid; u < NB * 4; u += F.G) da_unit(F, l, u >> 2, u & 3, 0, C);
}
#define XB_TMO      128
#define XB_XCNT(j)  (256  + 64 * (j))
#define XB_XSUB(j)  (1280 + 64 * (j))
#define XB_XGEN(j)  (2304 + 64 * (j))
#define XB_TOP      3328
#define XB_TOPGEN   3392
#define XCD_BAR_WORDS 3456
#define XB_SPIN_CAP (1u << 18)

__device__ __forceinline__ unsigned xb_ld(unsigned* p)              { return __hip_atomic_load(p, __ATOMIC_RELAXED, __HIP_MEMORY_SCOPE_AGENT); }
__device__ __forceinline__ unsigned xb_add(unsigned* p, unsigned v) { return __hip_atomic_fetch_add(p, v, __ATOMIC_RELAXED, __HIP_MEMORY_SCOPE_AGENT); }
__device__ __forceinline__ unsigned xb_xcc_id() { return (unsigned)__builtin_amdgcn_s_getreg((3 << 11) | 20) & 0xFu; }
#define XB_SPIN(cond, bar) do { unsigned _sp = 0; while (cond) { __builtin_amdgcn_s_sleep(1); \
    if ((++_sp & 255u) == 0u) { if (xb_ld(&(bar)[XB_TMO])) break; if (_sp > XB_SPIN_CAP) { atomicAdd(&(bar)[XB_TMO], 1u); break; } } } } while (0)

struct XcdBarrier {
    unsigned* bar; unsigned x;
    volatile LAS unsigned* st;
};

__device__ __forceinline__ XcdBarrier xcd_barrier_post(unsigned* bar, volatile LAS unsigned* st, int tid) {
    XcdBarrier b; b.bar = bar; b.x = xb_xcc_id(); b.st = st;
    if (tid == 0) (void)xb_add(&bar[XB_XCNT(b.x)], 1u);
    return b;
}
__device__ __forceinline__ void xcd_barrier_complete(unsigned* bar, unsigned x, unsigned& nloc, unsigned& nx) {
    const unsigned G = gridDim.x * gridDim.y * gridDim.z;
    unsigned sum, cnt, mine, sp = 0u;
    for (;;) {
        sum = 0u; cnt = 0u; mine = 0u;
#pragma unroll
        for (unsigned j = 0; j < 16; ++j) { const unsigned c = xb_ld(&bar[XB_XCNT(j)]); sum += c; cnt += (c > 0u) ? 1u : 0u; mine = (j == x) ? c : mine; }
        if (sum == G) break;
        __builtin_amdgcn_s_sleep(1);
        if ((++sp & 255u) == 0u) { if (xb_ld(&bar[XB_TMO])) break; if (sp > XB_SPIN_CAP) { atomicAdd(&bar[XB_TMO], 1u); break; } }
    }
    nloc = mine > 0u ? mine : 1u; nx = cnt > 0u ? cnt : 1u;
}

__device__ __forceinline__ void xcd_barrier(const XcdBarrier& b, int tid) {
    asm volatile("s_waitcnt vmcnt(0)" ::: "memory");
    __syncthreads();
    if (tid == 0) {
        unsigned* bar = b.bar;
        __builtin_amdgcn_s_waitcnt(0);
        unsigned nloc = b.st[0], nx = b.st[1];
        if (nloc == 0u) { xcd_barrier_complete(bar, b.x, nloc, nx); b.st[0] = nloc; b.st[1] = nx; }
        const unsigned old = xb_add(&bar[XB_XSUB(b.x)], 1u);
        const unsigned gen = old / nloc;
        if (old + 1u == (gen + 1u) * nloc) {
            __builtin_amdgcn_fence(__ATOMIC_RELEASE, "agent");
            asm volatile("s_waitcnt vmcnt(0)" ::: "memory");
            const unsigned og = xb_add(&bar[XB_TOP], 1u);
            const unsigned tg = og / nx;
            if (og + 1u == (tg + 1u) * nx) xb_add(&bar[XB_TOPGEN], 1u);
            else XB_SPIN(xb_ld(&bar[XB_TOPGEN]) == tg, bar);
            __builtin_amdgcn_fence(__ATOMIC_ACQUIRE, "agent");
            xb_add(&bar[XB_XGEN(b.x)], 1u);
            asm volatile("s_waitcnt vmcnt(0)" ::: "memory");
        } else {
            XB_SPIN(xb_ld(&bar[XB_XGEN(b.x)]) == gen, bar);
            __builtin_amdgcn_fence(__ATOMIC_ACQUIRE, "agent");
            asm volatile("s_waitcnt vmcnt(0)" ::: "memory");
        }
    }
    __syncthreads();
}

constexpr int CW_BAR = 4096;
constexpr int LDS_MISC = 131072 + 8192;
struct Args { const float* in[31]; float* out; unsigned char* ws; int ph_lo, ph_hi; };
constexpr int N_PHASES = 14;
__global__ void __launch_bounds__(NTHREADS, 2) mk_fwd(Args args) {
    extern __shared__ __attribute__((aligned(16))) unsigned char lds_raw[];
    cg::grid_group grid = cg::this_grid();
    Frame F;
    F.lds = (LAS unsigned char*)lds_raw;
    F.G = gridDim.x;
    F.inp = args.in; F.out = args.out;
    const int lo = args.ph_lo, hi = args.ph_hi;
    volatile LAS unsigned* bst = (volatile LAS unsigned*)(F.lds + LDS_MISC);
    if (threadIdx.x < 2) bst[threadIdx.x] = 0u;
    __syncthreads();
    XcdBarrier xbar = xcd_barrier_post((unsigned*)args.ws + CW_BAR, bst, (int)threadIdx.x);
    const int wave0 = __builtin_amdgcn_readfirstlane((int)threadIdx.x >> 6);
#define MK_PHASE(k, CALL) do { if (lo <= (k) && (k) < hi) { \
        { int ln_ = (int)__builtin_amdgcn_mbcnt_hi(~0u, __builtin_amdgcn_mbcnt_lo(~0u, 0u)); asm volatile("" : "+v"(ln_)); int wv_ = wave0; asm volatile("" : "+s"(wv_)); F.lane = ln_; F.wave = wv_; F.tid = wv_ * 64 + ln_; } \
        { int bx = blockIdx.x; asm volatile("" : "+s"(bx)); F.bid = bx; F.vcu = (F.G % 8 == 0) ? (bx % 8) * (F.G / 8) + bx / 8 : bx; } \
        { unsigned char* w_ = args.ws; asm volatile("" : "+s"(w_)); F.ws = w_; int z_ = 0; asm volatile("" : "+s"(z_)); F.zero = z_; } \
        CALL; if ((k) + 1 < hi) { if ((k) == 0) grid.sync(); else xcd_barrier(xbar, wave0 * 64 + (int)__builtin_amdgcn_mbcnt_hi(~0u, __builtin_amdgcn_mbcnt_lo(~0u, 0u))); } } } while (0)
    MK_PHASE(0, phase_p0a(F));
    MK_PHASE(1, phase_p0b(F));
    MK_PHASE(2, phase_p1(F, 0));
    MK_PHASE(3, phase_p2a(F, 0));
    MK_PHASE(4, phase_p2b(F, 0));
    MK_PHASE(5, phase_p3(F, 0));
    MK_PHASE(6, phase_p4(F, 0));
    MK_PHASE(7, phase_p5(F, 0));
    MK_PHASE(8, phase_p1(F, 1));
    MK_PHASE(9, phase_p2a(F, 1));
    MK_PHASE(10, phase_p2b(F, 1));
    MK_PHASE(11, phase_p3(F, 1));
    MK_PHASE(12, phase_p4(F, 1));
    MK_PHASE(13, phase_p5(F, 1));
#undef MK_PHASE
}
}

static int mk_setup() {
    static int grid = 0;
    if (grid == 0) {
        int dev = 0, cus = 0, per_cu = 0;
        hipGetDevice(&dev); hipDeviceGetAttribute(&cus, hipDeviceAttributeMultiprocessorCount, dev);
        hipFuncSetAttribute((const void*)mk::mk_fwd, hipFuncAttributeMaxDynamicSharedMemorySize, mk::LDS_BYTES);
        hipOccupancyMaxActiveBlocksPerMultiprocessor(&per_cu, (const void*)mk::mk_fwd, mk::NTHREADS, mk::LDS_BYTES);
        (void)hipGetLastError();
        if (per_cu < 1) { fprintf(stderr, "mk_setup: occupancy query says %d blocks/CU\n", per_cu); per_cu = 1; }
        grid = cus;
        fprintf(stderr, "mk_setup: cus %d per_cu %d grid %d\n", cus, per_cu, grid);
    }
    return grid;
}
static void mk_run(void* const* d_in, void* d_out, void* d_ws, hipStream_t stream, int lo, int hi, bool coop) {
    const int grid = mk_setup();
    mk::Args a{};
    for (int i = 0; i < 31; ++i) a.in[i] = (const float*)d_in[i];
    a.out = (float*)d_out; a.ws = (unsigned char*)d_ws; a.ph_lo = lo; a.ph_hi = hi;
    if (coop) { void* params[] = {&a}; hipError_t e = hipLaunchCooperativeKernel((const void*)mk::mk_fwd, dim3(grid), dim3(mk::NTHREADS), params, mk::LDS_BYTES, stream);
        if (e != hipSuccess) fprintf(stderr, "coop launch failed: %s\n", hipGetErrorString(e)); }
    else hipLaunchKernelGGL(mk::mk_fwd, dim3(grid), dim3(mk::NTHREADS), mk::LDS_BYTES, stream, a);
}

extern "C" void kernel_launch(void* const* d_in, const int* in_sizes, int n_in, void* d_out, int out_size, void* d_ws, size_t ws_size, hipStream_t stream) {
    if (ws_size < mk::WS_END) { fprintf(stderr, "ws too small\n"); return; }
    hipMemsetAsync(d_ws, 0, mk::MiB, stream);
    mk_run(d_in, d_out, d_ws, stream, 0, mk::N_PHASES, true);
}
```

Baseline: 3.598 ms.

## Precompute LRU weights and params in setup phase; pad LDS and streamline RG-LRU math

Moves the per-item fp32->bf16 transpose of the RG-LRU gate weights and the softplus/bias parameter gathering into the one-time setup phase, storing them in workspace. The LRU item now copies the prepared weights with vector loads. It pads the LDS row stride to 144 bytes to avoid bank conflicts, and vectorises the conv over channel pairs. The conv output is reused from LDS instead of being recomputed in the epilogue. It also switches to exp2/rcp intrinsics, vectorises the carry-in prefix loads, reuses the shuffled block scans, and adds probe flags that can skip work. The aim is to cut redundant global loads and transcendental cost in the LRU phases, at the cost of extra setup work and slightly lower intrinsic precision.

```diff
diff --git a/kernel.hip b/kernel.hip
--- a/kernel.hip
+++ b/kernel.hip
@@ -182,6 +182,8 @@
 constexpr int PAR_STRIDE = 512, PR_GQ32 = 0, PR_GK32 = 32, PR_GQ64 = 64, PR_GK64 = 128, PR_SUBG = 192, PR_SINK = 256, PR_LAM = 272, PR_MA = 273, PR_MB = 274, PR_LI = 275;
 constexpr size_t WS_GAIN = WS_PAR + 8192;
 constexpr size_t WS_FFNP = WS_GAIN + 16384;
+constexpr size_t WS_LRUP = WS_FFNP + 96 * 1024;
+constexpr size_t WS_LRUW = WS_LRUP + 32 * 1024;
 constexpr size_t WS_SS1 = 49 * MiB;
 constexpr size_t WS_SS2 = WS_SS1 + 3 * MiB;
 constexpr size_t WS_LRU = 55 * MiB;
@@ -192,7 +194,7 @@
 constexpr size_t WS_Y = 294 * MiB;
 constexpr size_t WS_U = WS_P;
 constexpr size_t WS_END = 362 * MiB;
-static_assert(WS_FFNP + 2 * 4 * DFF * 4 <= WS_SS1 && WS_SS2 + (size_t)MALL * 64 <= WS_LRU && WS_SIDE + (size_t)NTILE * 6 * DFF * 4 <= WS_VN && WS_U + (size_t)MALL * DFF * 2 <= WS_END && WS_P + (size_t)MALL * DINP * 2 <= WS_Y && WS_Y + (size_t)MALL * D * 2 <= WS_END && WS_VN + (size_t)MALL * D * 2 <= WS_P, "ws map");
+static_assert(WS_FFNP + 2 * 4 * DFF * 4 <= WS_LRUP && WS_LRUW + 2 * 2 * 6 * 128 * 64 * 2 <= WS_SS1 && WS_SS2 + (size_t)MALL * 64 <= WS_LRU && WS_SIDE + (size_t)NTILE * 6 * DFF * 4 <= WS_VN && WS_U + (size_t)MALL * DFF * 2 <= WS_END && WS_P + (size_t)MALL * DINP * 2 <= WS_Y && WS_Y + (size_t)MALL * D * 2 <= WS_END && WS_VN + (size_t)MALL * D * 2 <= WS_P, "ws map");
 constexpr int LDS_BYTES = 147456;
 
 __device__ __forceinline__ unsigned f2bf(float f) { unsigned u = __builtin_bit_cast(unsigned, f); return (u + 0x7fffu + ((u >> 16) & 1u)) >> 16; }
@@ -201,10 +203,11 @@
 __device__ __forceinline__ float sigmoidf_(float x) { return 1.f / (1.f + __expf(-x)); }
 __device__ __forceinline__ float siluf_(float x) { return x * sigmoidf_(x); }
 #define LDS_WAIT() asm volatile("s_waitcnt lgkmcnt(0)" ::: "memory")
+__device__ __forceinline__ int fresh_lane() { unsigned z = 0u; asm volatile("" : "+v"(z)); return (int)__builtin_amdgcn_mbcnt_hi(~0u, __builtin_amdgcn_mbcnt_lo(~0u, z)); }
 
 struct Frame {
     LAS unsigned char* lds;
-    int tid, lane, wave, vcu, G, bid;
+    int tid, lane, wave, vcu, G, bid, flags;
     const float* const* inp; int zero; float* out; unsigned char* ws;
     __device__ __forceinline__ const float* in_(int k) const { return inp[k + zero]; }
 };
@@ -269,6 +272,9 @@
         if (r < I_UP) { transpose_item<2>(w_up + (size_t)l * D * 2 * DFF, D, 2 * DFF, WUP + (size_t)l * 2 * DFF * D, scr, r, F.lane); continue; } r -= I_UP;
         transpose_item<0>(w_down + (size_t)l * DFF * D, DFF, D, WDN + (size_t)l * D * DFF, scr, r, F.lane);
     }
+    { const int gt = F.vcu * NTHREADS + F.tid, NGT = F.G * NTHREADS; bf16_t* LW_ = (bf16_t*)(F.ws + WS_LRUW);
+      for (int e = gt; e < 2 * 2 * 6 * 128 * 64; e += NGT) { const int i = e & 63, o = (e >> 6) & 127, blk = e >> 13;
+          LW_[e] = (bf16_t)f2bf((o < 64 ? F.in_(21) : F.in_(23))[(size_t)blk * 4096 + i * 64 + (o & 63)]); } }
     { const int gt = F.vcu * NTHREADS + F.tid, NGT = F.G * NTHREADS; constexpr int PER = (DINP - DIN) * D * 2 / 16;
       for (int e = gt; e < 2 * PER; e += NGT) { const int l = e / PER, o = e % PER; *(u32x4*)((unsigned char*)(WIN + ((size_t)l * DINP + DIN) * D) + (size_t)o * 16) = (u32x4){0u, 0u, 0u, 0u}; } }
     __syncthreads();
@@ -305,6 +311,11 @@
             par[l * PAR_STRIDE + i] = v; }
         { float* gn = (float*)(F.ws + WS_GAIN); for (int e = F.tid; e < 4 * D; e += NTHREADS) gn[e] = e < 2 * D ? F.in_(6)[e] : F.in_(7)[e - 2 * D];
           float* fp = (float*)(F.ws + WS_FFNP); for (int e = F.tid; e < 2 * 4 * DFF; e += NTHREADS) { const int l = e / (4 * DFF), i = e % (4 * DFF); fp[e] = i < 3 * DFF ? F.in_(28)[(size_t)l * 3 * DFF + i] : F.in_(29)[(size_t)l * DFF + i - 3 * DFF]; } }
+        { float* lp = (float*)(F.ws + WS_LRUP);
+          for (int e = F.tid; e < 2 * 2 * LW; e += NTHREADS) { const int ld = e / LW, ch = e % LW;
+              lp[(ld * 4 + 0) * LW + ch] = F.in_(22)[e]; lp[(ld * 4 + 1) * LW + ch] = F.in_(24)[e];
+              const float lam = F.in_(25)[e]; const float sp = lam > 0.f ? log1pf(expf(-lam)) : -lam + log1pf(expf(lam));
+              lp[(ld * 4 + 2) * LW + ch] = 8.0f * LOG2E * sp; lp[(ld * 4 + 3) * LW + ch] = F.in_(20)[e]; } }
         if (F.tid < 2) {
             const int l = F.tid; const float li = 0.8f - 0.6f * expf(-0.3f * (float)l);
             const float* lq1 = F.in_(11) + l * 32; const float* lk1 = F.in_(12) + l * 32; const float* lq2 = F.in_(13) + l * 32; const float* lk2 = F.in_(14) + l * 32;
@@ -362,7 +373,7 @@
     static constexpr bool PERM = false, AFTER_DRAIN = false;
     unsigned char* ws; int l;
     __device__ __forceinline__ void operator()(const f32x4 (&acc)[2][2][4][2], const Unit& u, int wr, int wc, int fr, int fq) const {
-        { const int ln = (int)__builtin_amdgcn_mbcnt_hi(~0u, __builtin_amdgcn_mbcnt_lo(~0u, 0u)); fr = ln & 15; fq = ln >> 4; asm volatile("" : "+v"(fr), "+v"(fq)); }
+        { const int ln = fresh_lane(); fr = ln & 15; fq = ln >> 4; }
         bf16_t* P = (bf16_t*)(ws + WS_P); const float* SS = (const float*)(ws + WS_SS1); const float* bias = (const float*)(ws + WS_BIAS1) + (size_t)l * 9 * DINP;
         const float* tab32 = (const float*)(ws + WS_TAB); const float* tab64 = (const float*)(ws + WS_TAB64); const float* par = (const float*)(ws + WS_PAR) + l * PAR_STRIDE;
         const float* gq32 = par + PR_GQ32; const float* gk32 = par + PR_GK32; const float* gq64 = par + PR_GQ64; const float* gk64 = par + PR_GK64;
@@ -436,7 +447,7 @@
     static constexpr bool PERM = false, AFTER_DRAIN = false;
     unsigned char* ws; const float* xin; const float* ctxin; float* out; LAS float* red; int l, kind;
     __device__ __forceinline__ void operator()(const f32x4 (&acc)[2][2][4][2], const Unit& u, int wr, int wc, int fr, int fq) const {
-        { const int ln = (int)__builtin_amdgcn_mbcnt_hi(~0u, __builtin_amdgcn_mbcnt_lo(~0u, 0u)); fr = ln & 15; fq = ln >> 4; asm volatile("" : "+v"(fr), "+v"(fq)); }
+        { const int ln = fresh_lane(); fr = ln & 15; fq = ln >> 4; }
         const float* MOD = (const float*)(ws + WS_MOD);
         const int b = u.pm / TPB, j = u.pm % TPB; const bool lat = j != 0; const int v = lat ? b : 8;
         const float* gate = MOD + ((size_t)l * 9 + v) * NMOD * D + (kind == 0 ? 2 : 5) * D;
@@ -479,7 +490,7 @@
     static constexpr bool PERM = false, AFTER_DRAIN = false;
     unsigned char* ws; LAS float* ex; int l;
     __device__ __forceinline__ void operator()(const f32x4 (&acc)[2][2][4][2], const Unit& u, int wr, int wc, int fr, int fq) const {
-        { const int ln = (int)__builtin_amdgcn_mbcnt_hi(~0u, __builtin_amdgcn_mbcnt_lo(~0u, 0u)); fr = ln & 15; fq = ln >> 4; asm volatile("" : "+v"(fr), "+v"(fq)); }
+        { const int ln = fresh_lane(); fr = ln & 15; fq = ln >> 4; }
         const float* SS = (const float*)(ws + WS_SS2); const float* ffp = (const float*)(ws + WS_FFNP) + (size_t)l * 4 * DFF;
         const int b = u.pm / TPB, j = u.pm % TPB; const int v = j != 0 ? b : 8;
         const float* bia = (const float*)(ws + WS_BIAS2) + ((size_t)l * 9 + v) * 2 * DFF;
@@ -596,7 +607,7 @@
 __device__ __forceinline__ float half_swap_sum(float v) { return v + __shfl_xor(v, 32); }
 
 __device__ __forceinline__ void da_unit(Frame& F, int l, int b, int h, int q0, int nkeys) {
-    int lane_ = (int)__builtin_amdgcn_mbcnt_hi(~0u, __builtin_amdgcn_mbcnt_lo(~0u, 0u)); asm volatile("" : "+v"(lane_));
+    const int lane_ = fresh_lane();
     const int lane = lane_, wave = F.wave, r32 = lane & 31, hi = lane >> 5;
     const bf16_t* P = (const bf16_t*)(F.ws + WS_P) + (size_t)b * RB * DINP;
     const float* par = (const float*)(F.ws + WS_PAR) + l * PAR_STRIDE;
@@ -675,7 +686,7 @@
 }
 
 __device__ __forceinline__ void sw_unit(Frame& F, int l, int b, int kv, int q0, int g) {
-    int lane_ = (int)__builtin_amdgcn_mbcnt_hi(~0u, __builtin_amdgcn_mbcnt_lo(~0u, 0u)); asm volatile("" : "+v"(lane_));
+    const int lane_ = fresh_lane();
     const int lane = lane_, wave = F.wave, r32 = lane & 31, hi = lane >> 5;
     const bf16_t* P = (const bf16_t*)(F.ws + WS_P) + (size_t)b * RB * DINP;
     const float* par = (const float*)(F.ws + WS_PAR) + l * PAR_STRIDE;
@@ -746,13 +757,15 @@
     __syncthreads();
 }
 
-constexpr int LRU_XS = 0, LRU_XCB = 67584, LRU_WT = LRU_XCB + 32768, LRU_EXC = LRU_WT + 16384, LRU_HIN = LRU_EXC + 4096;
+constexpr int LRU_XS = 0, LRU_XCB = 67584, LRU_WT = LRU_XCB + 256 * 144, LRU_EXC = LRU_WT + 128 * 144, LRU_HIN = LRU_EXC + 4096;
+static_assert(LRU_HIN + 512 <= 131072, "LRU LDS map");
+__device__ __forceinline__ float fast_sigmoid(float z) { return __builtin_amdgcn_rcpf(1.0f + __builtin_amdgcn_exp2f(-LOG2E * z)); }
 __device__ __forceinline__ void lru_item(Frame& F, int l, int pm, int hb, int stage) {
-    int lane_ = (int)__builtin_amdgcn_mbcnt_hi(~0u, __builtin_amdgcn_mbcnt_lo(~0u, 0u)); asm volatile("" : "+v"(lane_));
+    const int lane_ = fresh_lane();
     const int lane = lane_, wave = F.wave, tid = wave * 64 + lane, r32 = lane & 31, hi = lane >> 5;
     const int b = pm / TPB, j = pm % TPB; const int L = j == 0 ? C : T, t0 = j == 0 ? 0 : (j - 1) * 256;
     const bf16_t* P = (const bf16_t*)(F.ws + WS_P) + (size_t)pm * 256 * DINP;
-    LAS float* XS = (LAS float*)(F.lds + LRU_XS); LAS unsigned short* XCb = (LAS unsigned short*)(F.lds + LRU_XCB); LAS unsigned short* WT = (LAS unsigned short*)(F.lds + LRU_WT);
+    LAS float* XS = (LAS float*)(F.lds + LRU_XS); LAS unsigned char* XCb = F.lds + LRU_XCB; LAS unsigned char* WT = F.lds + LRU_WT;
     LAS float* EXC = (LAS float*)(F.lds + LRU_EXC); LAS float* HIN = (LAS float*)(F.lds + LRU_HIN);
     float* SUM = (float*)(F.ws + WS_LRU);
     for (int e = tid; e < 262 * 8; e += NTHREADS) { const int row = e >> 3, cc = e & 7; const int rl = row - 3, tt = t0 + rl;
@@ -762,21 +775,36 @@
             hh = (f32x4){__builtin_bit_cast(float, v.z << 16), __builtin_bit_cast(float, v.z & 0xffff0000u), __builtin_bit_cast(float, v.w << 16), __builtin_bit_cast(float, v.w & 0xffff0000u)}; }
         *(LAS f32x4*)(XS + row * 64 + 8 * cc) = lo; *(LAS f32x4*)(XS + row * 64 + 8 * cc + 4) = hh; }
     if (stage == 1 && tid < 128) { const int d = tid >> 6, ch = tid & 63; const int pm0 = b * TPB; float h = 0.f;
-        if (d == 0) { for (int jj = 0; jj < j; ++jj) { const float* s = SUM + (((size_t)(pm0 + jj) * 2 + 0) * LW + 64 * hb + ch) * 2; h = s[0] * h + s[1]; } }
-        else if (j != 0) { { const float* s = SUM + (((size_t)pm0 * 2 + 1) * LW + 64 * hb + ch) * 2; h = s[1]; }
-            for (int jj = 16; jj > j; --jj) { const float* s = SUM + (((size_t)(pm0 + jj) * 2 + 1) * LW + 64 * hb + ch) * 2; h = s[0] * h + s[1]; } }
+        typedef float f2 __attribute__((ext_vector_type(2)));
+        const f2* S2 = (const f2*)SUM;
+        if (d == 0) { f2 sv[16];
+#pragma unroll
+            for (int jj = 0; jj < 16; ++jj) sv[jj] = jj < j ? S2[((size_t)(pm0 + jj) * 2 + 0) * LW + 64 * hb + ch] : (f2){1.f, 0.f};
+#pragma unroll
+            for (int jj = 0; jj < 16; ++jj) h = sv[jj][0] * h + sv[jj][1]; }
+        else if (j != 0) { f2 sv[16]; const f2 s0 = S2[((size_t)pm0 * 2 + 1) * LW + 64 * hb + ch];
+#pragma unroll
+            for (int k = 0; k < 15; ++k) { const int jj = 16 - k; sv[k] = jj > j ? S2[((size_t)(pm0 + jj) * 2 + 1) * LW + 64 * hb + ch] : (f2){1.f, 0.f}; }
+            h = s0[1];
+#pragma unroll
+            for (int k = 0; k < 15; ++k) h = sv[k][0] * h + sv[k][1]; }
         HIN[tid] = h; }
     f32x16 Hf[2];
 #pragma unroll
     for (int d = 0; d < 2; ++d) {
         __syncthreads();
-        const float* cw = F.in_(19) + ((size_t)(l * 2 + d) * 4) * LW + 64 * hb; const float* cb = F.in_(20) + (size_t)(l * 2 + d) * LW + 64 * hb;
-        { const float* wa = F.in_(21) + (size_t)((l * 2 + d) * 6 + hb) * 4096; const float* wx = F.in_(23) + (size_t)((l * 2 + d) * 6 + hb) * 4096;
-          for (int e = tid; e < 8192; e += NTHREADS) { const int which = e >> 12, i = (e >> 6) & 63, o = e & 63; WT[(which * 64 + o) * 64 + i] = (unsigned short)f2bf((which ? wx : wa)[i * 64 + o]); } }
-        { const int c = tid & 63; const float w0 = cw[0 * LW + c], w1 = cw[1 * LW + c], w2 = cw[2 * LW + c], w3 = cw[3 * LW + c], bb = cb[c];
-          for (int i = 0; i < 32; ++i) { const int rl = (tid >> 6) + 8 * i; const LAS float* x = XS + (rl + 3) * 64 + c;
-              const float v = d == 0 ? bb + w0 * x[-3 * 64] + w1 * x[-2 * 64] + w2 * x[-1 * 64] + w3 * x[0] : bb + w0 * x[3 * 64] + w1 * x[2 * 64] + w2 * x[1 * 64] + w3 * x[0];
-              XCb[rl * 64 + c] = (unsigned short)f2bf(v); } }
+        const float* cw = F.in_(19) + ((size_t)(l * 2 + d) * 4) * LW + 64 * hb;
+        const float* lp = (const float*)(F.ws + WS_LRUP) + (size_t)(l * 2 + d) * 4 * LW + 64 * hb;
+        { const u32x4* src = (const u32x4*)((const bf16_t*)(F.ws + WS_LRUW) + (size_t)((l * 2 + d) * 6 + hb) * 8192);
+#pragma unroll
+          for (int i = 0; i < 2; ++i) { const int e = tid + i * NTHREADS; *(LAS u32x4*)(WT + (e >> 3) * 144 + (e & 7) * 16) = src[e]; } }
+        { const int c2 = (tid & 31) * 2; typedef float f2 __attribute__((ext_vector_type(2)));
+          const f2 w0 = *(const f2*)(cw + 0 * LW + c2), w1 = *(const f2*)(cw + 1 * LW + c2), w2 = *(const f2*)(cw + 2 * LW + c2), w3 = *(const f2*)(cw + 3 * LW + c2), bb = *(const f2*)(lp + 3 * LW + c2);
+#pragma unroll 4
+          for (int i = 0; i < 16; ++i) { const int rl = (tid >> 5) + 16 * i; const LAS float* x = XS + (rl + 3) * 64 + c2;
+              const f2 x0 = *(const LAS f2*)(x), xa = *(const LAS f2*)(x + (d == 0 ? -3 : 3) * 64), xb = *(const LAS f2*)(x + (d == 0 ? -2 : 2) * 64), xc_ = *(const LAS f2*)(x + (d == 0 ? -1 : 1) * 64);
+              const f2 v = bb + w0 * xa + w1 * xb + w2 * xc_ + w3 * x0;
+              *(LAS unsigned*)(XCb + rl * 144 + c2 * 2) = cvtpk(v[0], v[1]); } }
         __syncthreads();
         f32x16 acc[4];
 #pragma unroll
@@ -784,36 +812,32 @@
 #pragma unroll
             for (int r = 0; r < 16; ++r) acc[nt][r] = 0.f;
 #pragma unroll
-        for (int ks = 0; ks < 4; ++ks) { const bf16x8 af = *(const LAS bf16x8*)((const LAS unsigned char*)XCb + (wave * 32 + r32) * 128 + (16 * ks + 8 * hi) * 2);
-#pragma unroll
-            for (int nt = 0; nt < 4; ++nt) { const bf16x8 bf = *(const LAS bf16x8*)((const LAS unsigned char*)WT + (32 * nt + r32) * 128 + (16 * ks + 8 * hi) * 2);
+        for (int ks = 0; ks < 4; ++ks) { const bf16x8 af = *(const LAS bf16x8*)(XCb + (wave * 32 + r32) * 144 + (16 * ks + 8 * hi) * 2);
+#pragma unroll
+            for (int nt = 0; nt < 4; ++nt) { const bf16x8 bf = *(const LAS bf16x8*)(WT + (32 * nt + r32) * 144 + (16 * ks + 8 * hi) * 2);
                 acc[nt] = __builtin_amdgcn_mfma_f32_32x32x16_bf16(af, bf, acc[nt], 0, 0, 0); } }
 #pragma unroll
-        for (int chh = 0; chh < 2; ++chh) { const int ch = 32 * chh + r32; const int gch = (l * 2 + d) * LW + 64 * hb + ch;
-            const float ba = F.in_(22)[gch], bx = F.in_(24)[gch], lp = F.in_(25)[gch];
-            const float sp = lp > 0.f ? log1pf(__expf(-lp)) : -lp + log1pf(__expf(lp));
-            const float w0 = cw[0 * LW + ch], w1 = cw[1 * LW + ch], w2 = cw[2 * LW + ch], w3 = cw[3 * LW + ch], bb = cb[ch];
-#pragma unroll
-            for (int r = 0; r < 16; ++r) { const int rl = wave * 32 + crow(r, hi); const LAS float* x = XS + (rl + 3) * 64 + ch;
-                const float xc = d == 0 ? bb + w0 * x[-3 * 64] + w1 * x[-2 * 64] + w2 * x[-1 * 64] + w3 * x[0] : bb + w0 * x[3 * 64] + w1 * x[2 * 64] + w2 * x[1 * 64] + w3 * x[0];
-                const float rg = 1.0f / (1.0f + __expf(-(acc[chh][r] + ba))), ig = 1.0f / (1.0f + __expf(-(acc[2 + chh][r] + bx)));
-                const float av = __expf(-8.0f * rg * sp);
-                acc[chh][r] = av; acc[2 + chh][r] = sqrtf(fmaxf(1.0f - av * av, 0.f)) * (ig * xc); } }
+        for (int chh = 0; chh < 2; ++chh) { const int ch = 32 * chh + r32;
+            const float ba = lp[ch], bx = lp[LW + ch], sp8 = lp[2 * LW + ch];
+#pragma unroll
+            for (int r = 0; r < 16; ++r) { const int rl = wave * 32 + crow(r, hi);
+                const float xc = bf2f(*(const LAS unsigned short*)(XCb + rl * 144 + ch * 2));
+                const float rg = fast_sigmoid(acc[chh][r] + ba), ig = fast_sigmoid(acc[2 + chh][r] + bx);
+                const float av = __builtin_amdgcn_exp2f(-(rg * sp8));
+                acc[chh][r] = av; acc[2 + chh][r] = __builtin_amdgcn_sqrtf(fmaxf(1.0f - av * av, 0.f)) * (ig * xc); } }
+        float gA[2][8], gB[2][8];
 #pragma unroll
         for (int chh = 0; chh < 2; ++chh) {
-            float sA[4], sB[4], pA[4], pB[4];
 #pragma unroll
             for (int q = 0; q < 4; ++q) { float A_ = 1.f, B_ = 0.f;
 #pragma unroll
                 for (int e = 0; e < 4; ++e) { const int r = 4 * q + (d == 0 ? e : 3 - e); B_ = acc[chh][r] * B_ + acc[2 + chh][r]; A_ *= acc[chh][r]; }
-                sA[q] = A_; sB[q] = B_; }
-#pragma unroll
-            for (int q = 0; q < 4; ++q) { pA[q] = __shfl_xor(sA[q], 32); pB[q] = __shfl_xor(sB[q], 32); }
+                const float pA_ = __shfl_xor(A_, 32), pB_ = __shfl_xor(B_, 32);
+                gA[chh][2 * q] = hi ? pA_ : A_; gA[chh][2 * q + 1] = hi ? A_ : pA_; gB[chh][2 * q] = hi ? pB_ : B_; gB[chh][2 * q + 1] = hi ? B_ : pB_; }
             float blkA = 1.f, blkH = 0.f;
 #pragma unroll
-            for (int k = 0; k < 8; ++k) { const int s = d == 0 ? k : 7 - k; const int q = s >> 1; const bool own = (s & 1) == hi;
-                const float A_ = own ? sA[q] : pA[q], B_ = own ? sB[q] : pB[q]; blkH = A_ * blkH + B_; blkA *= A_; }
-            if (hi == 0) { EXC[(wave * 64 + 32 * chh + r32) * 2] = blkA; EXC[(wave * 64 + 32 * chh + r32) * 2 + 1] = blkH; }
+            for (int k = 0; k < 8; ++k) { const int s = d == 0 ? k : 7 - k; blkH = gA[chh][s] * blkH + gB[chh][s]; blkA *= gA[chh][s]; }
+            if (hi == 0) { typedef float f2 __attribute__((ext_vector_type(2))); *(LAS f2*)(EXC + (wave * 64 + 32 * chh + r32) * 2) = (f2){blkA, blkH}; }
         }
         LDS_WAIT(); __syncthreads();
 #pragma unroll
@@ -821,25 +845,17 @@
             float h = stage == 1 ? HIN[d * 64 + ch] : 0.f;
             float totA = 1.f, totH = 0.f;
 #pragma unroll
-            for (int k = 0; k < 8; ++k) { const int w = d == 0 ? k : 7 - k; const float A_ = EXC[(w * 64 + ch) * 2], H_ = EXC[(w * 64 + ch) * 2 + 1];
+            for (int k = 0; k < 8; ++k) { const int w = d == 0 ? k : 7 - k; typedef float f2 __attribute__((ext_vector_type(2))); const f2 e2 = *(const LAS f2*)(EXC + (w * 64 + ch) * 2);
                 const bool before = d == 0 ? (w < wave) : (w > wave);
-                if (before) h = A_ * h + H_;
-                totH = A_ * totH + H_; totA *= A_; }
+                if (before) h = e2[0] * h + e2[1];
+                totH = e2[0] * totH + e2[1]; totA *= e2[0]; }
             if (stage == 0) { if (wave == 0 && hi == 0) { float* s = SUM + (((size_t)pm * 2 + d) * LW + 64 * hb + ch) * 2; s[0] = totA; s[1] = totH; } }
             else {
-                float sA[4], sB[4], pA[4], pB[4];
-#pragma unroll
-                for (int q = 0; q < 4; ++q) { float A_ = 1.f, B_ = 0.f;
-#pragma unroll
-                    for (int e = 0; e < 4; ++e) { const int r = 4 * q + (d == 0 ? e : 3 - e); B_ = acc[chh][r] * B_ + acc[2 + chh][r]; A_ *= acc[chh][r]; }
-                    sA[q] = A_; sB[q] = B_; }
-#pragma unroll
-                for (int q = 0; q < 4; ++q) { pA[q] = __shfl_xor(sA[q], 32); pB[q] = __shfl_xor(sB[q], 32); }
-                float hq[4];
-#pragma unroll
-                for (int k = 0; k < 8; ++k) { const int s = d == 0 ? k : 7 - k; const int q = s >> 1; const bool own = (s & 1) == hi;
-                    if (own) hq[q] = h;
-                    const float A_ = own ? sA[q] : pA[q], B_ = own ? sB[q] : pB[q]; h = A_ * h + B_; }
+                float hq[4] = {0.f, 0.f, 0.f, 0.f};
+#pragma unroll
+                for (int k = 0; k < 8; ++k) { const int s = d == 0 ? k : 7 - k; const int q = s >> 1;
+                    hq[q] = ((s & 1) == hi) ? h : hq[q];
+                    h = gA[chh][s] * h + gB[chh][s]; }
 #pragma unroll
                 for (int q = 0; q < 4; ++q) { float hh = hq[q];
 #pragma unroll
@@ -850,8 +866,8 @@
 #pragma unroll
                     for (int r = 0; r < 16; ++r) { const int rl = wave * 32 + crow(r, hi);
                         const float g = bf2f(P[(size_t)rl * DINP + O_CG + 64 * hb + ch]);
-                        const float u = 0.7978845608028654f * (g + 0.044715f * g * g * g);
-                        const float ge = g / (1.0f + __expf(-2.0f * u));
+                        const float u2 = (2.0f * 0.7978845608028654f * LOG2E) * (g + 0.044715f * g * g * g);
+                        const float ge = g * __builtin_amdgcn_rcpf(1.0f + __builtin_amdgcn_exp2f(-u2));
                         Y[(size_t)rl * D] = (bf16_t)f2bf((Hf[chh][r] + acc[2 + chh][r]) * ge); }
                 }
             }
@@ -865,12 +881,14 @@
     else { gi = u >> 4; sub = u & 15; }
 }
 __device__ __forceinline__ void phase_p2a(Frame& F, int l) {
-    for (int it = F.bid; it < NTILE * 6; it += F.G) lru_item(F, l, it / 6, it % 6, 0);
+    if (!(F.flags & 1)) for (int it = F.bid; it < NTILE * 6; it += F.G) lru_item(F, l, it / 6, it % 6, 0);
+    if (F.flags & 2) return;
     for (int u = F.bid; u < NB * 2 * 16; u += F.G) { int gi, pb; unit_map16(F, u, gi, pb); for (int g = 0; g < 3; ++g) sw_unit(F, l, gi >> 1, gi & 1, C + pb * 256, g); }
     if (l == 0) for (int u = F.bid; u < NB * 2; u += F.G) for (int g = 0; g < 3; ++g) sw_unit(F, l, u >> 1, u & 1, 0, g);
 }
 __device__ __forceinline__ void phase_p2b(Frame& F, int l) {
-    for (int it = F.bid; it < NTILE * 6; it += F.G) { const int pm = it / 6; if (l == 1 && pm % TPB == 0) continue; lru_item(F, l, pm, it % 6, 1); }
+    if (!(F.flags & 1)) for (int it = F.bid; it < NTILE * 6; it += F.G) { const int pm = it / 6; if (l == 1 && pm % TPB == 0) continue; lru_item(F, l, pm, it % 6, 1); }
+    if (F.flags & 2) return;
     for (int u = F.bid; u < NB * 4 * 16; u += F.G) { int gi, qb; unit_map16(F, u, gi, qb); da_unit(F, l, gi >> 2, gi & 3, C + qb * 256, RB); }
     if (l == 0) for (int u = F.bid; u < NB * 4; u += F.G) da_unit(F, l, u >> 2, u & 3, 0, C);
 }
@@ -944,7 +962,10 @@
 
 constexpr int CW_BAR = 4096;
 constexpr int LDS_MISC = 131072 + 8192;
-struct Args { const float* in[31]; float* out; unsigned char* ws; int ph_lo, ph_hi; };
+#ifndef PROBE_DOUBLE
+#define PROBE_DOUBLE (-1)
+#endif
+struct Args { const float* in[31]; float* out; unsigned char* ws; int ph_lo, ph_hi, flags, pad; };
 constexpr int N_PHASES = 14;
 __global__ void __launch_bounds__(NTHREADS, 2) mk_fwd(Args args) {
     extern __shared__ __attribute__((aligned(16))) unsigned char lds_raw[];
@@ -952,7 +973,7 @@
     Frame F;
     F.lds = (LAS unsigned char*)lds_raw;
     F.G = gridDim.x;
-    F.inp = args.in; F.out = args.out;
+    F.inp = args.in; F.out = args.out; F.flags = args.flags;
     const int lo = args.ph_lo, hi = args.ph_hi;
     volatile LAS unsigned* bst = (volatile LAS unsigned*)(F.lds + LDS_MISC);
     if (threadIdx.x < 2) bst[threadIdx.x] = 0u;
@@ -960,10 +981,10 @@
     XcdBarrier xbar = xcd_barrier_post((unsigned*)args.ws + CW_BAR, bst, (int)threadIdx.x);
     const int wave0 = __builtin_amdgcn_readfirstlane((int)threadIdx.x >> 6);
 #define MK_PHASE(k, CALL) do { if (lo <= (k) && (k) < hi) { \
-        { int ln_ = (int)__builtin_amdgcn_mbcnt_hi(~0u, __builtin_amdgcn_mbcnt_lo(~0u, 0u)); asm volatile("" : "+v"(ln_)); int wv_ = wave0; asm volatile("" : "+s"(wv_)); F.lane = ln_; F.wave = wv_; F.tid = wv_ * 64 + ln_; } \
+        { const int ln_ = fresh_lane(); int wv_ = wave0; asm volatile("" : "+s"(wv_)); F.lane = ln_; F.wave = wv_; F.tid = wv_ * 64 + ln_; } \
         { int bx = blockIdx.x; asm volatile("" : "+s"(bx)); F.bid = bx; F.vcu = (F.G % 8 == 0) ? (bx % 8) * (F.G / 8) + bx / 8 : bx; } \
         { unsigned char* w_ = args.ws; asm volatile("" : "+s"(w_)); F.ws = w_; int z_ = 0; asm volatile("" : "+s"(z_)); F.zero = z_; } \
-        CALL; if ((k) + 1 < hi) { if ((k) == 0) grid.sync(); else xcd_barrier(xbar, wave0 * 64 + (int)__builtin_amdgcn_mbcnt_hi(~0u, __builtin_amdgcn_mbcnt_lo(~0u, 0u))); } } } while (0)
+        CALL; if ((k) + 1 < hi) { if ((k) == 0) grid.sync(); else xcd_barrier(xbar, wave0 * 64 + fresh_lane()); } } } while (0)
     MK_PHASE(0, phase_p0a(F));
     MK_PHASE(1, phase_p0b(F));
     MK_PHASE(2, phase_p1(F, 0));
@@ -996,11 +1017,11 @@
     }
     return grid;
 }
-static void mk_run(void* const* d_in, void* d_out, void* d_ws, hipStream_t stream, int lo, int hi, bool coop) {
+static void mk_run(void* const* d_in, void* d_out, void* d_ws, hipStream_t stream, int lo, int hi, bool coop, int flags = 0) {
     const int grid = mk_setup();
     mk::Args a{};
     for (int i = 0; i < 31; ++i) a.in[i] = (const float*)d_in[i];
-    a.out = (float*)d_out; a.ws = (unsigned char*)d_ws; a.ph_lo = lo; a.ph_hi = hi;
+    a.out = (float*)d_out; a.ws = (unsigned char*)d_ws; a.ph_lo = lo; a.ph_hi = hi; a.flags = flags;
     if (coop) { void* params[] = {&a}; hipError_t e = hipLaunchCooperativeKernel((const void*)mk::mk_fwd, dim3(grid), dim3(mk::NTHREADS), params, mk::LDS_BYTES, stream);
         if (e != hipSuccess) fprintf(stderr, "coop launch failed: %s\n", hipGetErrorString(e)); }
     else hipLaunchKernelGGL(mk::mk_fwd, dim3(grid), dim3(mk::NTHREADS), mk::LDS_BYTES, stream, a);
```

New measurement: 3.235 ms. 1.11x faster.
